# Kernel tuning notes

Measured on AMD Instinct MI355X. Metric: run time of the kernel, lower is better.

The kernel has to match this reference:

```python
"""One inference step of a hybrid diffusion / flow-matching backbone (DEPTH layers), run for two request groups with shared weights.

Each layer: adaLN modulation from SiLU(cond) (cond = c for latent tokens, c_ctx for context tokens) ->
pre-RMSNorm -> ONE combined input projection whose columns are partitioned among four parallel mixers
(A: bidirectional chunkwise retention, B: bidirectional RG-LRU after a centred width-4 depthwise conv,
 C: windowed GQA with per-head sink logit + QK-norm + 2-D axial rotary on latents,
 D: bidirectional S5 complex-diagonal SSM + GLU) plus per-branch gate logits -> each branch projected to
D_MODEL -> per-channel sigmoid-gated sum -> one output projection -> gated residual;
then pre-RMSNorm + adaLN -> squared-ReLU MLP -> gated residual.
Context tokens read only context tokens; latent tokens read all context tokens (softmax: context keys in the
same softmax; scans: each direction starts from that direction's final context state).

Inputs:
  x_prompt (BATCH, SEQ, D_MODEL)        context tokens of new requests (group i)
  x_sample (DEC_BATCH, DEC_SEQ, D_MODEL) noisy latent tokens on a GRID_W-wide grid (group ii)
  cache_attn_k, cache_attn_v (DEC_BATCH, DEPTH, PAST_LEN, ATT_KV_HEADS, HEAD_DIM)
  state_ret   (DEC_BATCH, DEPTH, 2, RET_HEADS, RET_DK, RET_DV)   [2 = forward, backward]
  state_lru   (DEC_BATCH, DEPTH, 2, LRU_WIDTH)
  state_ssm_re, state_ssm_im (DEC_BATCH, DEPTH, 2, SSM_GROUPS, SSM_STATE)
  c (DEC_BATCH, D_MODEL), c_ctx (D_MODEL,), then per-layer weights stacked on a leading DEPTH axis.
Outputs (tuple):
  y_prompt (BATCH, SEQ, D_MODEL), y_sample (DEC_BATCH, DEC_SEQ, D_MODEL),
  new_attn_k, new_attn_v (BATCH, DEPTH, SEQ, ATT_KV_HEADS, HEAD_DIM),
  new_ret (BATCH, DEPTH, 2, RET_HEADS, RET_DK, RET_DV), new_lru (BATCH, DEPTH, 2, LRU_WIDTH),
  new_ssm_re, new_ssm_im (BATCH, DEPTH, 2, SSM_GROUPS, SSM_STATE)
"""
import math
import jax, jax.numpy as jnp
from jax import lax
import numpy as np

D_MODEL = 2048
BATCH = 32
SEQ = 256
DEPTH = 4
DEC_BATCH = 8
DEC_SEQ = 2048
PAST_LEN = 256

GRID_W = 64
BLOCK = 128
EPS = 1e-6
NEG_INF = -1e30
RET_HEADS = 4
RET_DK = 128
RET_DV = 128
RET_WIDTH = RET_HEADS * RET_DV
LRU_WIDTH = 512
LRU_BLOCKS = 4
LRU_BLOCK_DIM = LRU_WIDTH // LRU_BLOCKS
CONV_W = 4
CONV_LEFT = 2
LRU_C = 8.0
ATT_Q_HEADS = 4
ATT_KV_HEADS = 2
ATT_GROUP = ATT_Q_HEADS // ATT_KV_HEADS
HEAD_DIM = 128
WINDOW = 128
ROPE_BASE = 10000.0
SSM_WIDTH = 512
SSM_GROUP = 16
SSM_GROUPS = SSM_WIDTH // SSM_GROUP
SSM_STATE = 64
N_BRANCH = 4
BRANCH_WIDTH = 512
D_FF = 4 * D_MODEL
IN_SIZES = (RET_WIDTH, RET_WIDTH, RET_WIDTH, RET_WIDTH, LRU_WIDTH, LRU_WIDTH,
            ATT_Q_HEADS * HEAD_DIM, ATT_KV_HEADS * HEAD_DIM, ATT_KV_HEADS * HEAD_DIM,
            SSM_WIDTH, N_BRANCH * D_MODEL)
IN_TOTAL = 4 * RET_WIDTH + 2 * LRU_WIDTH + (ATT_Q_HEADS + 2 * ATT_KV_HEADS) * HEAD_DIM + SSM_WIDTH + N_BRANCH * D_MODEL


def rms_norm(x, g):
    xf = x.astype(jnp.float32)
    y = xf * lax.rsqrt(jnp.mean(xf * xf, axis=-1, keepdims=True) + EPS)
    return (y * g.astype(jnp.float32)).astype(x.dtype)


def linear_scan(a, b, h0):
    b = b.at[:, 0].add(a[:, 0] * h0)
    def comb(l, r):
        return (l[0] * r[0], r[0] * l[1] + r[1])
    _, h = lax.associative_scan(comb, (a, b), axis=1)
    return h


def retention_scan(q, k, v, log_gamma, s0):
    B_, L = q.shape[:2]
    n = L // BLOCK
    qc = q.reshape(B_, n, BLOCK, RET_HEADS, RET_DK)
    kc = k.reshape(B_, n, BLOCK, RET_HEADS, RET_DK)
    vc = v.reshape(B_, n, BLOCK, RET_HEADS, RET_DV)
    idx = jnp.arange(BLOCK, dtype=jnp.float32)
    rel = idx[:, None] - idx[None, :]
    decay = jnp.where(rel >= 0, jnp.exp(jnp.maximum(rel, 0.0)[None] * log_gamma[:, None, None]), 0.0)
    scores = jnp.einsum('bnihd,bnjhd->bnhij', qc, kc) * decay
    intra = jnp.einsum('bnhij,bnjhe->bnihe', scores, vc)
    w_end = jnp.exp((BLOCK - 1 - idx)[:, None] * log_gamma[None, :])
    kv = jnp.einsum('bnjhd,bnjhe->bnhde', kc * w_end[..., None], vc)
    chunk_decay = jnp.exp(BLOCK * log_gamma)[:, None, None]
    def step(s, kv_n):
        return chunk_decay * s + kv_n, s
    s_last, s_in = lax.scan(step, s0, jnp.moveaxis(kv, 1, 0))
    w_in = jnp.exp((idx + 1)[:, None] * log_gamma[None, :])
    cross = jnp.einsum('bnihd,bnhde->bnihe', qc * w_in[..., None], jnp.moveaxis(s_in, 0, 1))
    return (intra + cross).reshape(B_, L, RET_HEADS, RET_DV), s_last


def retention(q, k, v, g, decay_logit, gn_gain, s0):
    B_, L, _ = q.shape
    f32 = jnp.float32
    q = q.astype(f32).reshape(B_, L, RET_HEADS, RET_DK) * RET_DK ** -0.5
    k = k.astype(f32).reshape(B_, L, RET_HEADS, RET_DK)
    v = v.astype(f32).reshape(B_, L, RET_HEADS, RET_DV)
    log_gamma = -jax.nn.softplus(-decay_logit.astype(f32))
    o_f, s_f = retention_scan(q, k, v, log_gamma[0], s0[:, 0])
    o_b, s_b = retention_scan(jnp.flip(q, 1), jnp.flip(k, 1), jnp.flip(v, 1), log_gamma[1], s0[:, 1])
    o = o_f + jnp.flip(o_b, 1)
    mu = jnp.mean(o, axis=-1, keepdims=True)
    var = jnp.mean(jnp.square(o - mu), axis=-1, keepdims=True)
    o = ((o - mu) * lax.rsqrt(var + EPS)).reshape(B_, L, RET_WIDTH) * gn_gain.astype(f32)
    return jax.nn.silu(g.astype(f32)) * o, jnp.stack([s_f, s_b], axis=1)


def centred_conv(x, w, b):
    L = x.shape[1]
    xp = jnp.pad(x, ((0, 0), (CONV_LEFT, CONV_W - 1 - CONV_LEFT), (0, 0)))
    return sum(xp[:, j:j + L] * w[j] for j in range(CONV_W)) + b


def rglru_scan(x, w_a, b_a, w_x, b_x, lam, h0):
    B_, L, _ = x.shape
    xb = x.reshape(B_, L, LRU_BLOCKS, LRU_BLOCK_DIM)
    r = jax.nn.sigmoid(jnp.einsum('blnd,nde->blne', xb, w_a).reshape(B_, L, LRU_WIDTH) + b_a)
    i = jax.nn.sigmoid(jnp.einsum('blnd,nde->blne', xb, w_x).reshape(B_, L, LRU_WIDTH) + b_x)
    log_a = -LRU_C * r * jax.nn.softplus(-lam.astype(jnp.float32))
    a = jnp.exp(log_a)
    b = jnp.sqrt(-jnp.expm1(2.0 * log_a)) * (i * x)
    return linear_scan(a, b, h0)


def rglru_mixer(x, gate, p, s0):
    xc = centred_conv(x, p['lru_conv_w'], p['lru_conv_b']).astype(jnp.float32)
    outs, finals = [], []
    for d in range(2):
        xd = xc if d == 0 else jnp.flip(xc, 1)
        h = rglru_scan(xd, p['lru_wa'][d], p['lru_ba'][d], p['lru_wx'][d], p['lru_bx'][d], p['lru_lambda'][d], s0[:, d])
        finals.append(h[:, -1])
        outs.append(h if d == 0 else jnp.flip(h, 1))
    y = jax.nn.gelu(gate.astype(jnp.float32)) * (outs[0] + outs[1])
    return y, jnp.stack(finals, axis=1)


def axial_rope(x):
    L = x.shape[1]
    t = jnp.arange(L)
    row = (t // GRID_W).astype(jnp.float32)
    col = (t % GRID_W).astype(jnp.float32)
    n_pairs = HEAD_DIM // 4
    freqs = ROPE_BASE ** (-jnp.arange(n_pairs, dtype=jnp.float32) / n_pairs)
    ang = jnp.concatenate([row[:, None] * freqs, col[:, None] * freqs], axis=-1)
    cos = jnp.cos(ang)[None, :, None, :].astype(x.dtype)
    sin = jnp.sin(ang)[None, :, None, :].astype(x.dtype)
    x1, x2 = x[..., :HEAD_DIM // 2], x[..., HEAD_DIM // 2:]
    return jnp.concatenate([x1 * cos - x2 * sin, x2 * cos + x1 * sin], axis=-1)


def sink_attend(q, k, v, sink, mask):
    s = jnp.einsum('bqkgd,bskd->bkgqs', q, k).astype(jnp.float32) * HEAD_DIM ** -0.5
    if mask is not None:
        s = jnp.where(mask, s, NEG_INF)
    snk = sink.astype(jnp.float32)[None, :, :, None, None]
    m = jnp.maximum(jnp.max(s, axis=-1, keepdims=True), snk)
    pr = jnp.exp(s - m)
    denom = jnp.sum(pr, axis=-1, keepdims=True) + jnp.exp(snk - m)
    return jnp.einsum('bkgqs,bskd->bqkgd', (pr / denom).astype(v.dtype), v)


def context_attention(q, k, v, sink):
    B_, L = q.shape[:2]
    n = L // BLOCK
    qb = jnp.moveaxis(q.reshape(B_, n, BLOCK, ATT_KV_HEADS, ATT_GROUP, HEAD_DIM), 1, 0)
    snk = sink.reshape(ATT_KV_HEADS, ATT_GROUP)
    out = lax.map(lambda qi: sink_attend(qi, k, v, snk, None), qb)
    return jnp.moveaxis(out, 0, 1).reshape(B_, L, ATT_Q_HEADS * HEAD_DIM)


def latent_attention(q, k, v, ck, cv, sink):
    B_, L = q.shape[:2]
    n = L // BLOCK
    P = ck.shape[1]
    qg = q.reshape(B_, L, ATT_KV_HEADS, ATT_GROUP, HEAD_DIM)
    pad = ((0, 0), (BLOCK, BLOCK), (0, 0), (0, 0))
    kp, vp = jnp.pad(k, pad), jnp.pad(v, pad)
    snk = sink.reshape(ATT_KV_HEADS, ATT_GROUP)
    off = jnp.arange(BLOCK)[:, None] - jnp.arange(3 * BLOCK)[None, :] + BLOCK
    ctx_mask = jnp.ones((BLOCK, P), dtype=bool)
    def blk(i):
        start = i * BLOCK
        qi = lax.dynamic_slice_in_dim(qg, start, BLOCK, axis=1)
        ki = lax.dynamic_slice_in_dim(kp, start, 3 * BLOCK, axis=1)
        vi = lax.dynamic_slice_in_dim(vp, start, 3 * BLOCK, axis=1)
        kpos = start - BLOCK + jnp.arange(3 * BLOCK)
        band = (jnp.abs(off) <= WINDOW) & ((kpos >= 0) & (kpos < L))[None, :]
        mask = jnp.concatenate([band, ctx_mask], axis=1)
        return sink_attend(qi, jnp.concatenate([ki, ck], axis=1), jnp.concatenate([vi, cv], axis=1), snk, mask)
    out = lax.map(blk, jnp.arange(n))
    return jnp.moveaxis(out, 0, 1).reshape(B_, L, ATT_Q_HEADS * HEAD_DIM)


def s5_scan(u, a_re, a_im, log_dt, b_re, b_im, c_re, c_im, h0):
    f32 = jnp.float32
    B_, L, _ = u.shape
    lam = lax.complex(a_re.astype(f32), a_im.astype(f32))
    dt = jnp.exp(log_dt.astype(f32))[:, None]
    a_bar = jnp.exp(lam * dt)
    b_bar = ((a_bar - 1.0) / lam)[..., None] * lax.complex(b_re.astype(f32), b_im.astype(f32))
    ug = u.reshape(B_, L, SSM_GROUPS, SSM_GROUP).astype(jnp.complex64)
    bu = jnp.einsum('blgc,gpc->blgp', ug, b_bar)
    a_seq = jnp.broadcast_to(a_bar, (1, L, SSM_GROUPS, SSM_STATE))
    h = linear_scan(a_seq, bu, h0)
    y = jnp.einsum('blgp,gcp->blgc', h, lax.complex(c_re.astype(f32), c_im.astype(f32))).real
    return y.reshape(B_, L, SSM_WIDTH), h[:, -1]


def s5_mixer(u, p, s0):
    f32 = jnp.float32
    uf = u.astype(f32)
    outs, finals = [], []
    for d in range(2):
        ud = uf if d == 0 else jnp.flip(uf, 1)
        y, hl = s5_scan(ud, p['ssm_a_re'][d], p['ssm_a_im'][d], p['ssm_log_dt'][d], p['ssm_b_re'][d],
                        p['ssm_b_im'][d], p['ssm_c_re'][d], p['ssm_c_im'][d], s0[:, d])
        finals.append(hl)
        outs.append(y if d == 0 else jnp.flip(y, 1))
    y = jax.nn.gelu(outs[0] + outs[1] + p['ssm_d'].astype(f32) * uf)
    out = y * jax.nn.sigmoid(y @ p['ssm_w_glu'].astype(f32) + p['ssm_b_glu'].astype(f32))
    return out, jnp.stack(finals, axis=1)


def token_mixers(h, p, ctx_cache):
    f32 = jnp.float32
    B_, L, _ = h.shape
    is_ctx = ctx_cache is None
    offs = [int(o) for o in np.cumsum(IN_SIZES)[:-1]]
    rq, rk, rv, rg, lx, lgate, aq, ak, av, su, gates = jnp.split(h @ p['w_in'], offs, axis=-1)
    if is_ctx:
        s_ret0 = jnp.zeros((B_, 2, RET_HEADS, RET_DK, RET_DV), f32)
        s_lru0 = jnp.zeros((B_, 2, LRU_WIDTH), f32)
        s_ssm0 = jnp.zeros((B_, 2, SSM_GROUPS, SSM_STATE), jnp.complex64)
    else:
        ck, cv, s_ret0, s_lru0, s_re0, s_im0 = ctx_cache
        s_ret0 = s_ret0.astype(f32)
        s_lru0 = s_lru0.astype(f32)
        s_ssm0 = lax.complex(s_re0.astype(f32), s_im0.astype(f32))
    o_ret, s_ret = retention(rq, rk, rv, rg, p['ret_decay_logit'], p['ret_gn'], s_ret0)
    o_lru, s_lru = rglru_mixer(lx, lgate, p, s_lru0)
    q = rms_norm(aq.reshape(B_, L, ATT_Q_HEADS, HEAD_DIM), p['att_q_norm'])
    k = rms_norm(ak.reshape(B_, L, ATT_KV_HEADS, HEAD_DIM), p['att_k_norm'])
    v = av.reshape(B_, L, ATT_KV_HEADS, HEAD_DIM)
    if is_ctx:
        o_att = context_attention(q, k, v, p['att_sink'])
    else:
        o_att = latent_attention(axial_rope(q), axial_rope(k), v, ck.astype(k.dtype), cv.astype(v.dtype), p['att_sink'])
    o_ssm, s_ssm = s5_mixer(su, p, s_ssm0)
    g = gates.reshape(B_, L, N_BRANCH, D_MODEL)
    merged = 0.0
    for n_b, o_b in enumerate((o_ret, o_lru, o_att, o_ssm)):
        merged = merged + jax.nn.sigmoid(g[:, :, n_b]) * (o_b.astype(h.dtype) @ p['w_br'][n_b])
    out = merged @ p['w_out']
    if is_ctx:
        return out, (k, v, s_ret, s_lru, s_ssm.real, s_ssm.imag)
    return out, None


def trunk_layer(x, cond, p, ctx_cache):
    mod = jax.nn.silu(cond) @ p['w_mod'] + p['b_mod']
    sh1, sc1, g1, sh2, sc2, g2 = jnp.split(mod[:, None, :], 6, axis=-1)
    h = rms_norm(x, p['norm1']) * (1.0 + sc1) + sh1
    out, st = token_mixers(h, p, ctx_cache)
    x = x + g1 * out
    h = rms_norm(x, p['norm2']) * (1.0 + sc2) + sh2
    f = jnp.square(jax.nn.relu(h @ p['w_ff1'])) @ p['w_ff2']
    return x + g2 * f, st


def setup_inputs(seed: int = 0) -> dict:
    key = jax.random.key(seed)
    keys = iter(jax.random.split(key, 64))
    f32 = jnp.float32
    def nrm(shape, scale):
        return jax.random.normal(next(keys), shape, f32) * scale
    def unif(shape, lo, hi):
        return jax.random.uniform(next(keys), shape, f32, lo, hi)
    gam = 1.0 - 2.0 ** (-5.0 - jnp.arange(RET_HEADS, dtype=f32))
    a0 = unif((DEPTH, 2, LRU_WIDTH), 0.9, 0.999)
    return {
        'x_prompt': nrm((BATCH, SEQ, D_MODEL), 1.0),
        'x_sample': nrm((DEC_BATCH, DEC_SEQ, D_MODEL), 1.0),
        'cache_attn_k': nrm((DEC_BATCH, DEPTH, PAST_LEN, ATT_KV_HEADS, HEAD_DIM), 1.0),
        'cache_attn_v': nrm((DEC_BATCH, DEPTH, PAST_LEN, ATT_KV_HEADS, HEAD_DIM), 1.0),
        'state_ret': nrm((DEC_BATCH, DEPTH, 2, RET_HEADS, RET_DK, RET_DV), 1.0),
        'state_lru': nrm((DEC_BATCH, DEPTH, 2, LRU_WIDTH), 0.5),
        'state_ssm_re': nrm((DEC_BATCH, DEPTH, 2, SSM_GROUPS, SSM_STATE), 0.1),
        'state_ssm_im': nrm((DEC_BATCH, DEPTH, 2, SSM_GROUPS, SSM_STATE), 0.1),
        'c': nrm((DEC_BATCH, D_MODEL), 1.0),
        'c_ctx': nrm((D_MODEL,), 1.0),
        'w_mod': nrm((DEPTH, D_MODEL, 6 * D_MODEL), 0.5 * D_MODEL ** -0.5),
        'b_mod': nrm((DEPTH, 6 * D_MODEL), 0.02),
        'norm1': 1.0 + nrm((DEPTH, D_MODEL), 0.02),
        'w_in': nrm((DEPTH, D_MODEL, IN_TOTAL), D_MODEL ** -0.5),
        'ret_decay_logit': jnp.log(gam / (1.0 - gam)) + nrm((DEPTH, 2, RET_HEADS), 0.1),
        'ret_gn': 1.0 + nrm((DEPTH, RET_WIDTH), 0.02),
        'lru_conv_w': nrm((DEPTH, CONV_W, LRU_WIDTH), CONV_W ** -0.5),
        'lru_conv_b': nrm((DEPTH, LRU_WIDTH), 0.02),
        'lru_wa': nrm((DEPTH, 2, LRU_BLOCKS, LRU_BLOCK_DIM, LRU_BLOCK_DIM), LRU_BLOCK_DIM ** -0.5),
        'lru_ba': nrm((DEPTH, 2, LRU_WIDTH), 0.02),
        'lru_wx': nrm((DEPTH, 2, LRU_BLOCKS, LRU_BLOCK_DIM, LRU_BLOCK_DIM), LRU_BLOCK_DIM ** -0.5),
        'lru_bx': nrm((DEPTH, 2, LRU_WIDTH), 0.02),
        'lru_lambda': jnp.log(a0 / (1.0 - a0)),
        'att_q_norm': 1.0 + nrm((DEPTH, HEAD_DIM), 0.02),
        'att_k_norm': 1.0 + nrm((DEPTH, HEAD_DIM), 0.02),
        'att_sink': nrm((DEPTH, ATT_Q_HEADS), 0.5),
        'ssm_a_re': -0.5 + nrm((DEPTH, 2, SSM_GROUPS, SSM_STATE), 0.01),
        'ssm_a_im': math.pi * jnp.arange(SSM_STATE, dtype=f32) + nrm((DEPTH, 2, SSM_GROUPS, SSM_STATE), 0.01),
        'ssm_log_dt': unif((DEPTH, 2, SSM_GROUPS), math.log(1e-3), math.log(1e-1)),
        'ssm_b_re': nrm((DEPTH, 2, SSM_GROUPS, SSM_STATE, SSM_GROUP), (2 * SSM_GROUP) ** -0.5),
        'ssm_b_im': nrm((DEPTH, 2, SSM_GROUPS, SSM_STATE, SSM_GROUP), (2 * SSM_GROUP) ** -0.5),
        'ssm_c_re': nrm((DEPTH, 2, SSM_GROUPS, SSM_GROUP, SSM_STATE), SSM_STATE ** -0.5),
        'ssm_c_im': nrm((DEPTH, 2, SSM_GROUPS, SSM_GROUP, SSM_STATE), SSM_STATE ** -0.5),
        'ssm_d': nrm((DEPTH, SSM_WIDTH), 1.0),
        'ssm_w_glu': nrm((DEPTH, SSM_WIDTH, SSM_WIDTH), SSM_WIDTH ** -0.5),
        'ssm_b_glu': nrm((DEPTH, SSM_WIDTH), 0.02),
        'w_br': nrm((DEPTH, N_BRANCH, BRANCH_WIDTH, D_MODEL), BRANCH_WIDTH ** -0.5),
        'w_out': nrm((DEPTH, D_MODEL, D_MODEL), D_MODEL ** -0.5),
        'norm2': 1.0 + nrm((DEPTH, D_MODEL), 0.02),
        'w_ff1': nrm((DEPTH, D_MODEL, D_FF), D_MODEL ** -0.5),
        'w_ff2': nrm((DEPTH, D_FF, D_MODEL), D_FF ** -0.5),
    }


def reference(x_prompt, x_sample, cache_attn_k, cache_attn_v, state_ret, state_lru, state_ssm_re, state_ssm_im,
              c, c_ctx, w_mod, b_mod, norm1, w_in, ret_decay_logit, ret_gn, lru_conv_w, lru_conv_b,
              lru_wa, lru_ba, lru_wx, lru_bx, lru_lambda, att_q_norm, att_k_norm, att_sink,
              ssm_a_re, ssm_a_im, ssm_log_dt, ssm_b_re, ssm_b_im, ssm_c_re, ssm_c_im, ssm_d,
              ssm_w_glu, ssm_b_glu, w_br, w_out, norm2, w_ff1, w_ff2):
    y_prompt, y_sample = x_prompt, x_sample
    cond_ctx = c_ctx[None, :]
    ks, vs, rets, lrus, sres, sims = [], [], [], [], [], []
    for l in range(DEPTH):
        p = {
            'w_mod': w_mod[l], 'b_mod': b_mod[l], 'norm1': norm1[l], 'w_in': w_in[l],
            'ret_decay_logit': ret_decay_logit[l], 'ret_gn': ret_gn[l],
            'lru_conv_w': lru_conv_w[l], 'lru_conv_b': lru_conv_b[l], 'lru_wa': lru_wa[l], 'lru_ba': lru_ba[l],
            'lru_wx': lru_wx[l], 'lru_bx': lru_bx[l], 'lru_lambda': lru_lambda[l],
            'att_q_norm': att_q_norm[l], 'att_k_norm': att_k_norm[l], 'att_sink': att_sink[l],
            'ssm_a_re': ssm_a_re[l], 'ssm_a_im': ssm_a_im[l], 'ssm_log_dt': ssm_log_dt[l],
            'ssm_b_re': ssm_b_re[l], 'ssm_b_im': ssm_b_im[l], 'ssm_c_re': ssm_c_re[l], 'ssm_c_im': ssm_c_im[l],
            'ssm_d': ssm_d[l], 'ssm_w_glu': ssm_w_glu[l], 'ssm_b_glu': ssm_b_glu[l],
            'w_br': w_br[l], 'w_out': w_out[l], 'norm2': norm2[l], 'w_ff1': w_ff1[l], 'w_ff2': w_ff2[l],
        }
        y_prompt, st = trunk_layer(y_prompt, cond_ctx, p, None)
        ks.append(st[0]); vs.append(st[1]); rets.append(st[2]); lrus.append(st[3]); sres.append(st[4]); sims.append(st[5])
        cache_l = (cache_attn_k[:, l], cache_attn_v[:, l], state_ret[:, l], state_lru[:, l],
                   state_ssm_re[:, l], state_ssm_im[:, l])
        y_sample, _ = trunk_layer(y_sample, c, p, cache_l)
    new_attn_k = jnp.stack(ks, axis=1)
    new_attn_v = jnp.stack(vs, axis=1)
    new_ret = jnp.stack(rets, axis=1)
    new_lru = jnp.stack(lrus, axis=1)
    new_ssm_re = jnp.stack(sres, axis=1)
    new_ssm_im = jnp.stack(sims, axis=1)
    return (y_prompt, y_sample, new_attn_k, new_attn_v, new_ret, new_lru, new_ssm_re, new_ssm_im)
```

## Files before the change

### kernel.hip

```cpp
#include <hip/hip_runtime.h>
#include <cstdio>
#include <cstdint>

#define LAS __attribute__((address_space(3)))
typedef unsigned short bf16_t;
typedef short bf16x8 __attribute__((ext_vector_type(8)));
typedef short s16x4 __attribute__((ext_vector_type(4)));
typedef float f32x4 __attribute__((ext_vector_type(4)));
typedef float f32x2 __attribute__((ext_vector_type(2)));
typedef unsigned u32x4 __attribute__((ext_vector_type(4)));
typedef unsigned u32x2 __attribute__((ext_vector_type(2)));

namespace pg8 {
constexpr int BM = 256, BK = 64, HALF = 128, HTB = HALF * BK * 2, STAGE_BYTES = 8 * HTB, NXCD = 8, WGM = 8;
__host__ __device__ __forceinline__ int lds_byte(int r, int c) { const int st = (r >> 4) * 2 + (c >> 5), rr = r & 15, cc = c & 31, ob = rr * 64 + cc * 2; return st * 1024 + (ob ^ (((ob >> 9) & 1) << 5)); }
__host__ __device__ __forceinline__ void stage_rc(int b, int& R, int& C) { const int st = b / 1024, sb = b % 1024, swz = sb ^ (((sb >> 9) & 1) << 5); R = (st >> 1) * 16 + swz / 64; C = (st & 1) * 32 + (swz % 64) / 2; }
__host__ __device__ __forceinline__ int perm32(int rho) { const int n = rho >> 4, i = rho & 15; return 8 * (i >> 2) + 4 * n + (i & 3); }
struct Unit { int pm, pn; };
struct Gemm { const bf16_t* A; const bf16_t* Bt; int M, N, K, lda, ldb, a_grp, a_gstride; };
struct StaticOrder {
    int nM, nN, nwg, G, c;
    __host__ __device__ void init(int M, int N, int G_, int c_) { nM = M / BM; nN = N / BM; nwg = nM * nN; G = G_; c = c_; }
    __host__ __device__ bool next(int i, Unit& u) const {
        const long L = (long)i * G + c; if (L >= nwg) return false;
        int wgid = (int)L; { const int q = nwg / NXCD, r = nwg % NXCD, xcd = wgid % NXCD, off = wgid / NXCD; wgid = (xcd < r ? xcd * (q + 1) : r * (q + 1) + (xcd - r) * q) + off; }
        const int nig = WGM * nN, gid = wgid / nig, fm = gid * WGM, gsz = (nM - fm) < WGM ? (nM - fm) : WGM;
        u.pm = fm + ((wgid % nig) % gsz); u.pn = (wgid % nig) / gsz; return true;
    }
};
__device__ __forceinline__ unsigned cvt_pk_bf16(float lo, float hi) { unsigned r; asm volatile("v_cvt_pk_bf16_f32 %0, %1, %2" : "=v"(r) : "v"(lo), "v"(hi)); return r; }

template <class Epi>
__device__ __forceinline__ void gemm_phase(LAS unsigned char* lds, const Gemm g, const StaticOrder& S, const Epi& E) {
    int tid = threadIdx.x; asm volatile("" : "+v"(tid)); const int wid = __builtin_amdgcn_readfirstlane(tid >> 6), lane = tid & 63, wr = wid >> 2, wc = wid & 3, fr = lane & 15, fq = lane >> 4;
    const int K = g.K, nt = K / BK;
    unsigned voffA[2], voffB[2];
#pragma unroll
    for (int i = 0; i < 2; ++i) { int R, C; stage_rc(tid * 16 + i * 8192, R, C); const int Rb = Epi::PERM ? ((R & ~31) + perm32(R & 31)) : R;
        voffA[i] = (unsigned)(R * g.lda + C) * 2u; voffB[i] = (unsigned)(Rb * g.ldb + C) * 2u; }
    const size_t kstep = (size_t)(BK * 2);
    const size_t hsA = (size_t)HALF * g.lda * 2, hsB = (size_t)HALF * g.ldb * 2;
    const unsigned ldsw = (unsigned)wid * 1024u;
    const int aoff = lds_byte(wr * 64 + fr, fq * 8), boff = lds_byte(wc * 32 + fr, fq * 8);
#define PG8_SA(b, h) (((b) * 2 + (h)) * HTB)
#define PG8_SB(b, h) ((4 + (b) * 2 + (h)) * HTB)
#define PG8_STAGE(bufoff, gbase, voff) do { _Pragma("unroll") for (int _i = 0; _i < 2; ++_i) \
        __builtin_amdgcn_global_load_lds((const unsigned*)((const char*)(gbase) + (voff)[_i]), (LAS unsigned*)(lds + (bufoff) + ldsw + _i * 8192), 16, 0, 0); } while (0)
#define PG8_LDA(dst, b, h) do { _Pragma("unroll") for (int m = 0; m < 4; ++m) _Pragma("unroll") for (int k = 0; k < 2; ++k) dst[m][k] = *(const LAS bf16x8*)(lds + PG8_SA(b, h) + aoff + m * 2048 + k * 1024); } while (0)
#define PG8_LDB(dst, b, h) do { _Pragma("unroll") for (int n = 0; n < 2; ++n) _Pragma("unroll") for (int k = 0; k < 2; ++k) dst[n][k] = *(const LAS bf16x8*)(lds + PG8_SB(b, h) + boff + n * 2048 + k * 1024); } while (0)
#define PG8_MMA(ai, bj, At, Bt) do { __builtin_amdgcn_s_setprio(1); _Pragma("unroll") for (int m = 0; m < 4; ++m) _Pragma("unroll") for (int n = 0; n < 2; ++n) _Pragma("unroll") for (int k = 0; k < 2; ++k) \
        acc[ai][bj][m][n] = __builtin_amdgcn_mfma_f32_16x16x32_bf16(Bt[n][k], At[m][k], acc[ai][bj][m][n], 0, 0, 0); __builtin_amdgcn_s_setprio(0); } while (0)
#define PG8_WAIT_V(n) asm volatile("s_waitcnt vmcnt(" #n ")" ::: "memory")
#define PG8_WAIT_L(n) asm volatile("s_waitcnt lgkmcnt(" #n ")" ::: "memory")
#define PG8_BAR __builtin_amdgcn_s_barrier()
#define PG8_SCHED __builtin_amdgcn_sched_barrier(0)
#define PG8_UA(u) ((const char*)g.A + (size_t)(u).pm * 2 * hsA + (size_t)(((u).pn / g.a_grp) * g.a_gstride) * 2)
#define PG8_UB(u) ((const char*)g.Bt + (size_t)(u).pn * 2 * hsB)
    Unit cur, nxt; int ui = 0;
    if (!S.next(0, cur)) return;
    f32x4 acc[2][2][4][2];
#pragma unroll
    for (int a = 0; a < 2; ++a)
#pragma unroll
        for (int b = 0; b < 2; ++b)
#pragma unroll
            for (int m = 0; m < 4; ++m)
#pragma unroll
                for (int n = 0; n < 2; ++n) acc[a][b][m][n] = (f32x4){0.f, 0.f, 0.f, 0.f};
    bf16x8 At[4][2], B0[2][2], B1[2][2];
    const char* cA = PG8_UA(cur); const char* cB = PG8_UB(cur);
    PG8_STAGE(PG8_SB(0, 0), cB, voffB); PG8_STAGE(PG8_SB(0, 1), cB + hsB, voffB); PG8_STAGE(PG8_SA(0, 0), cA, voffA); PG8_STAGE(PG8_SA(0, 1), cA + hsA, voffA);
    if (wr == 1) PG8_BAR;
    PG8_WAIT_V(2); PG8_BAR;
    PG8_STAGE(PG8_SB(1, 0), cB + kstep, voffB); PG8_STAGE(PG8_SA(1, 0), cA + kstep, voffA); PG8_STAGE(PG8_SB(1, 1), cB + hsB + kstep, voffB);
    PG8_WAIT_V(6); PG8_BAR;
    for (;;) {
        const bool has_next = S.next(ui + 1, nxt);
        const char* nA = has_next ? PG8_UA(nxt) : cA; const char* nB = has_next ? PG8_UB(nxt) : cB;
        for (int t = 0; t < nt; t += 2) {
            const bool last = (t == nt - 2);
            const char* a1 = cA + (size_t)(t + 1) * kstep;
            const char* a2 = last ? nA : cA + (size_t)(t + 2) * kstep; const char* b2 = last ? nB : cB + (size_t)(t + 2) * kstep;
            const char* a3 = a2 + kstep; const char* b3 = b2 + kstep;
            PG8_LDB(B0, 0, 0); PG8_LDB(B1, 0, 1); PG8_SCHED; PG8_LDA(At, 0, 0); PG8_STAGE(PG8_SA(1, 1), a1 + hsA, voffA);
            PG8_WAIT_V(8); PG8_WAIT_L(0); PG8_BAR; PG8_MMA(0, 0, At, B0); PG8_MMA(0, 1, At, B1); PG8_BAR; PG8_SCHED;
            PG8_LDA(At, 0, 1); PG8_STAGE(PG8_SB(0, 0), b2, voffB); PG8_STAGE(PG8_SB(0, 1), b2 + hsB, voffB); PG8_STAGE(PG8_SA(0, 0), a2, voffA);
            PG8_WAIT_V(8); PG8_WAIT_L(0); PG8_BAR; PG8_MMA(1, 0, At, B0); PG8_MMA(1, 1, At, B1); PG8_BAR; PG8_SCHED;
            PG8_LDB(B0, 1, 0); PG8_LDB(B1, 1, 1); PG8_SCHED; PG8_LDA(At, 1, 0); PG8_STAGE(PG8_SA(0, 1), a2 + hsA, voffA);
            PG8_WAIT_V(8); PG8_WAIT_L(0); PG8_BAR; PG8_MMA(0, 0, At, B0); PG8_MMA(0, 1, At, B1); PG8_BAR; PG8_SCHED;
            PG8_LDA(At, 1, 1); PG8_STAGE(PG8_SB(1, 0), b3, voffB); PG8_STAGE(PG8_SB(1, 1), b3 + hsB, voffB); PG8_STAGE(PG8_SA(1, 0), a3, voffA);
            PG8_WAIT_V(8); PG8_WAIT_L(0); PG8_BAR; PG8_MMA(1, 0, At, B0); PG8_MMA(1, 1, At, B1); PG8_BAR; PG8_SCHED;
        }
        if (wr == 0) PG8_BAR;
        E(acc, cur, wr, wc, fr, fq);
        if (!has_next) break;
#pragma unroll
        for (int a = 0; a < 2; ++a)
#pragma unroll
            for (int b = 0; b < 2; ++b)
#pragma unroll
                for (int m = 0; m < 4; ++m)
#pragma unroll
                    for (int n = 0; n < 2; ++n) acc[a][b][m][n] = (f32x4){0.f, 0.f, 0.f, 0.f};
        cur = nxt; cA = nA; cB = nB; ++ui;
        if (wr == 1) PG8_BAR;
    }
    PG8_WAIT_V(0);
    PG8_BAR;
#undef PG8_SA
#undef PG8_SB
#undef PG8_STAGE
#undef PG8_LDA
#undef PG8_LDB
#undef PG8_MMA
#undef PG8_WAIT_V
#undef PG8_WAIT_L
#undef PG8_BAR
#undef PG8_SCHED
#undef PG8_UA
#undef PG8_UB
}
}
#define XB_TMO      128
#define XB_XCNT(j)  (256  + 64 * (j))
#define XB_XSUB(j)  (1280 + 64 * (j))
#define XB_XGEN(j)  (2304 + 64 * (j))
#define XB_TOP      3328
#define XB_TOPGEN   3392
#define XCD_BAR_WORDS 3456
#define XB_SPIN_CAP (1u << 18)

__device__ __forceinline__ unsigned xb_ld(unsigned* p)              { return __hip_atomic_load(p, __ATOMIC_RELAXED, __HIP_MEMORY_SCOPE_AGENT); }
__device__ __forceinline__ unsigned xb_add(unsigned* p, unsigned v) { return __hip_atomic_fetch_add(p, v, __ATOMIC_RELAXED, __HIP_MEMORY_SCOPE_AGENT); }
__device__ __forceinline__ unsigned xb_xcc_id() { return (unsigned)__builtin_amdgcn_s_getreg((3 << 11) | 20) & 0xFu; }
#define XB_SPIN(cond, bar) do { unsigned _sp = 0; while (cond) { __builtin_amdgcn_s_sleep(1); \
    if ((++_sp & 255u) == 0u) { if (xb_ld(&(bar)[XB_TMO])) break; if (_sp > XB_SPIN_CAP) { atomicAdd(&(bar)[XB_TMO], 1u); break; } } } } while (0)

struct XcdBarrier {
    unsigned* bar; unsigned x;
    volatile LAS unsigned* st;
};

__device__ __forceinline__ XcdBarrier xcd_barrier_post(unsigned* bar, volatile LAS unsigned* st) {
    XcdBarrier b; b.bar = bar; b.x = xb_xcc_id(); b.st = st;
    if (threadIdx.x == 0) (void)xb_add(&bar[XB_XCNT(b.x)], 1u);
    return b;
}
__device__ __forceinline__ void xcd_barrier_complete(unsigned* bar, unsigned x, unsigned& nloc, unsigned& nx) {
    const unsigned G = gridDim.x * gridDim.y * gridDim.z;
    unsigned sum, cnt, mine, sp = 0u;
    for (;;) {
        sum = 0u; cnt = 0u; mine = 0u;
#pragma unroll
        for (unsigned j = 0; j < 16; ++j) { const unsigned c = xb_ld(&bar[XB_XCNT(j)]); sum += c; cnt += (c > 0u) ? 1u : 0u; mine = (j == x) ? c : mine; }
        if (sum == G) break;
        __builtin_amdgcn_s_sleep(1);
        if ((++sp & 255u) == 0u) { if (xb_ld(&bar[XB_TMO])) break; if (sp > XB_SPIN_CAP) { atomicAdd(&bar[XB_TMO], 1u); break; } }
    }
    nloc = mine > 0u ? mine : 1u; nx = cnt > 0u ? cnt : 1u;
}

__device__ __forceinline__ void xcd_barrier(const XcdBarrier& b) {
    asm volatile("s_waitcnt vmcnt(0)" ::: "memory");
    __syncthreads();
    if (threadIdx.x == 0) {
        unsigned* bar = b.bar;
        __builtin_amdgcn_s_waitcnt(0);
        unsigned nloc = b.st[0], nx = b.st[1];
        if (nloc == 0u) { xcd_barrier_complete(bar, b.x, nloc, nx); b.st[0] = nloc; b.st[1] = nx; }
        const unsigned old = xb_add(&bar[XB_XSUB(b.x)], 1u);
        const unsigned gen = old / nloc;
        if (old + 1u == (gen + 1u) * nloc) {
            __builtin_amdgcn_fence(__ATOMIC_RELEASE, "agent");
            asm volatile("s_waitcnt vmcnt(0)" ::: "memory");
            const unsigned og = xb_add(&bar[XB_TOP], 1u);
            const unsigned tg = og / nx;
            if (og + 1u == (tg + 1u) * nx) xb_add(&bar[XB_TOPGEN], 1u);
            else XB_SPIN(xb_ld(&bar[XB_TOPGEN]) == tg, bar);
            __builtin_amdgcn_fence(__ATOMIC_ACQUIRE, "agent");
            xb_add(&bar[XB_XGEN(b.x)], 1u);
            asm volatile("s_waitcnt vmcnt(0)" ::: "memory");
        } else {
            XB_SPIN(xb_ld(&bar[XB_XGEN(b.x)]) == gen, bar);
            __builtin_amdgcn_fence(__ATOMIC_ACQUIRE, "agent");
            asm volatile("s_waitcnt vmcnt(0)" ::: "memory");
        }
    }
    __syncthreads();
}

constexpr int D = 2048, MCTX = 8192, MLAT = 16384, MTOK = 24576, DEPTH = 4, DFF = 8192;
constexpr int NPROJ = 4608;
constexpr int C_RQ = 0, C_RK = 512, C_RV = 1024, C_RG = 1536, C_LX = 2048, C_LG = 2560, C_AQ = 3072, C_AK = 3584, C_AV = 3840, C_SU = 4096;
constexpr int NCHUNK16 = MTOK / 16;
constexpr int NCHUNK128 = MTOK / 128;
constexpr float EPS = 1e-6f, LOG2E = 1.4426950408889634f;
enum { I_XP = 0, I_XS, I_CK, I_CV, I_SRET, I_SLRU, I_SSRE, I_SSIM, I_C, I_CCTX, I_WMOD, I_BMOD, I_NORM1, I_WIN, I_RDEC, I_RGN, I_LCW, I_LCB, I_LWA, I_LBA, I_LWX, I_LBX, I_LLAM,
       I_QN, I_KN, I_SINK, I_SARE, I_SAIM, I_SLDT, I_SBRE, I_SBIM, I_SCRE, I_SCIM, I_SD, I_SWGLU, I_SBGLU, I_WBR, I_WOUT, I_NORM2, I_WFF1, I_WFF2, N_IN };
constexpr size_t O_YP = 0, O_YS = 16777216, O_NK = 50331648, O_NV = 58720256, O_NRET = 67108864, O_NLRU = 83886080, O_NSRE = 84017152, O_NSIM = 84541440, O_END = 85065728;
constexpr size_t MiB = 1u << 20;
constexpr size_t WS_CTL = 0, CTL_ZERO_BYTES = 1 * MiB;
constexpr size_t WS_MOD = 1 * MiB;
constexpr size_t WS_A16 = 3 * MiB;
constexpr size_t WS_SSMK = 4 * MiB;
constexpr size_t WS_SSMC = 20 * MiB;
constexpr size_t WS_SSMB = 36 * MiB;
constexpr size_t WS_WGLU = 52 * MiB;
constexpr size_t WS_WLRU = 54 * MiB;
constexpr size_t WS_WIN1 = 62 * MiB;
constexpr size_t WS_WGATE = 134 * MiB;
constexpr size_t WS_WBR = 262 * MiB;
constexpr size_t WS_WOUT = 294 * MiB;
constexpr size_t WS_WFF1 = 326 * MiB;
constexpr size_t WS_WFF2 = 454 * MiB;
constexpr size_t WS_H = 582 * MiB;
constexpr size_t WS_PROJ = 678 * MiB;
constexpr size_t WS_O = 894 * MiB;
constexpr size_t WS_P = 990 * MiB;
constexpr size_t WS_MG = 1374 * MiB;
constexpr size_t WS_END = 1470 * MiB;
constexpr size_t WS_XC = WS_P;
constexpr size_t WS_LA = WS_XC + 24 * MiB;
constexpr size_t WS_LB = WS_LA + 48 * MiB;
constexpr size_t WS_HF = WS_LB + 48 * MiB;
constexpr size_t WS_YS = WS_HF + 48 * MiB;
constexpr size_t WS_BU = WS_YS + 24 * MiB;
constexpr size_t WS_HS = WS_BU + 48 * MiB;
constexpr size_t WS_KV = WS_HS + 24 * MiB;
constexpr size_t WS_SIN = WS_KV + 96 * MiB;
static_assert(WS_SIN + 48 * MiB <= WS_END, "mixer temporaries fit");
constexpr int CW_BAR = 4096;
constexpr int LDS_BYTES = 147456, LDS_MISC = 143360;

typedef const float* fptr_t;
typedef __attribute__((address_space(4))) const fptr_t* tab_t;
__device__ __forceinline__ tab_t in_tab() { tab_t t = (tab_t)__builtin_amdgcn_kernarg_segment_ptr(); asm volatile("" : "+s"(t)); return t; }
#define INP(i) (in_tab()[i])
__device__ __forceinline__ float bf2f(unsigned short b) { return __uint_as_float(((unsigned)b) << 16); }
__device__ __forceinline__ float bflo(unsigned w) { return __uint_as_float(w << 16); }
__device__ __forceinline__ float bfhi(unsigned w) { return __uint_as_float(w & 0xffff0000u); }
__device__ __forceinline__ unsigned pk2(float lo, float hi) { return pg8::cvt_pk_bf16(lo, hi); }
__device__ __forceinline__ bf16x8 pack8(const f32x4 a, const f32x4 b) { u32x4 w; w.x = pk2(a[0], a[1]); w.y = pk2(a[2], a[3]); w.z = pk2(b[0], b[1]); w.w = pk2(b[2], b[3]); return __builtin_bit_cast(bf16x8, w); }
__device__ __forceinline__ float sigmoidf_(float x) { return __builtin_amdgcn_rcpf(1.0f + __builtin_amdgcn_exp2f(-x * LOG2E)); }
__device__ __forceinline__ float siluf_(float x) { return x * sigmoidf_(x); }
__device__ __forceinline__ float gelu_tanh(float x) {
    const float u = 0.7978845608028654f * (x + 0.044715f * x * x * x); return x * sigmoidf_(2.0f * u); }
__device__ __forceinline__ f32x4 mfma16(bf16x8 a, bf16x8 b, f32x4 c) { return __builtin_amdgcn_mfma_f32_16x16x32_bf16(a, b, c, 0, 0, 0); }
__device__ __forceinline__ bf16x8 frag_tr(const LAS unsigned char* img, int ldb, int klo, int khi, int n0, int lane) {
    const int q = (lane & 15) >> 2, p = lane & 3;
    const s16x4 lo = __builtin_amdgcn_ds_read_tr16_b64_v4i16((LAS s16x4*)(img + (klo + q) * ldb + (n0 + 4 * p) * 2));
    const s16x4 hi = __builtin_amdgcn_ds_read_tr16_b64_v4i16((LAS s16x4*)(img + (khi + q) * ldb + (n0 + 4 * p) * 2));
    return __builtin_shufflevector(lo, hi, 0, 1, 2, 3, 4, 5, 6, 7);
}
template <int R> __device__ __forceinline__ void stage_rows(LAS unsigned char* img, int ldl, const bf16_t* src, size_t ldg, int tid) {
#pragma unroll
    for (int c = tid; c < R * 16; c += 512) { const int row = c >> 4, ch = c & 15; *(LAS u32x4*)(img + row * ldl + ch * 16) = *(const u32x4*)(src + (size_t)row * ldg + ch * 8); }
}
__device__ __forceinline__ int mod_row(int pm) { return pm < 32 ? 0 : 1 + ((pm - 32) >> 3); }

struct EpiStore {
    static constexpr bool PERM = true;
    bf16_t* O; int ldc; int relu2;
    __device__ __forceinline__ void operator()(const f32x4 (&acc)[2][2][4][2], const pg8::Unit& u, int wr, int wc, int fr, int fq) const {
        const int row0 = u.pm * 256 + wr * 64 + fr, col0 = u.pn * 256 + wc * 32 + 8 * fq;
#pragma unroll
        for (int ai = 0; ai < 2; ++ai)
#pragma unroll
            for (int m = 0; m < 4; ++m) { bf16_t* rowp = O + (size_t)(row0 + ai * 128 + m * 16) * ldc + col0;
#pragma unroll
                for (int bj = 0; bj < 2; ++bj) { f32x4 v0 = acc[ai][bj][m][0], v1 = acc[ai][bj][m][1];
                    if (relu2) {
#pragma unroll
                        for (int j = 0; j < 4; ++j) { const float a = fmaxf(v0[j], 0.f), b = fmaxf(v1[j], 0.f); v0[j] = a * a; v1[j] = b * b; } }
                    u32x4 w; w.x = pk2(v0[0], v0[1]); w.y = pk2(v0[2], v0[3]); w.z = pk2(v1[0], v1[1]); w.w = pk2(v1[2], v1[3]);
                    *(u32x4*)(rowp + bj * 128) = w; } }
    }
};
struct EpiResid {
    static constexpr bool PERM = false;
    const float* X; float* Xo; const float* gmod;
    __device__ __forceinline__ void operator()(const f32x4 (&acc)[2][2][4][2], const pg8::Unit& u, int wr, int wc, int fr, int fq) const {
        const int row0 = u.pm * 256 + wr * 64 + fr, col0 = u.pn * 256 + wc * 32 + 4 * fq;
        const float* gp = gmod + (size_t)mod_row(u.pm) * 12288 + col0;
        f32x4 gv[2][2];
#pragma unroll
        for (int bj = 0; bj < 2; ++bj)
#pragma unroll
            for (int n = 0; n < 2; ++n) gv[bj][n] = *(const f32x4*)(gp + bj * 128 + n * 16);
#pragma unroll
        for (int ai = 0; ai < 2; ++ai)
#pragma unroll
            for (int m = 0; m < 4; ++m) { const size_t ro = (size_t)(row0 + ai * 128 + m * 16) * D + col0;
#pragma unroll
                for (int bj = 0; bj < 2; ++bj)
#pragma unroll
                    for (int n = 0; n < 2; ++n) { const size_t o = ro + bj * 128 + n * 16; *(f32x4*)(Xo + o) = *(const f32x4*)(X + o) + gv[bj][n] * acc[ai][bj][m][n]; } }
    }
};
struct EpiGate {
    static constexpr bool PERM = false;
    const bf16_t* P; bf16_t* MG;
    __device__ __forceinline__ void operator()(const f32x4 (&acc)[2][2][4][2], const pg8::Unit& u, int wr, int wc, int fr, int fq) const {
        const int row0 = u.pm * 256 + wr * 64 + fr, ch0 = u.pn * 64 + wc * 16 + 4 * fq;
#pragma unroll
        for (int ai = 0; ai < 2; ++ai)
#pragma unroll
            for (int m = 0; m < 4; ++m) { const size_t row = (size_t)(row0 + ai * 128 + m * 16);
                f32x4 s = (f32x4){0.f, 0.f, 0.f, 0.f};
#pragma unroll
                for (int b = 0; b < 4; ++b) { const u32x2 pw = *(const u32x2*)(P + row * 8192 + b * 2048 + ch0); const f32x4 a = acc[ai][b >> 1][m][b & 1];
                    s[0] += sigmoidf_(a[0]) * bflo(pw.x); s[1] += sigmoidf_(a[1]) * bfhi(pw.x); s[2] += sigmoidf_(a[2]) * bflo(pw.y); s[3] += sigmoidf_(a[3]) * bfhi(pw.y); }
                u32x2 w; w.x = pk2(s[0], s[1]); w.y = pk2(s[2], s[3]); *(u32x2*)(MG + row * D + ch0) = w; }
    }
};
struct EpiLru {
    static constexpr bool PERM = true;
    const bf16_t* XC; bf16_t* LA; bf16_t* LB; const float* ba; const float* bx; const float* lam;
    __device__ __forceinline__ void operator()(const f32x4 (&acc)[2][2][4][2], const pg8::Unit& u, int wr, int wc, int fr, int fq) const {
        const int row0 = u.pm * 256 + wr * 64 + fr, d = u.pn >> 2, ch0 = (u.pn & 3) * 128 + wc * 32 + 8 * fq;
        float bav[8], bxv[8], spv[8];
#pragma unroll
        for (int e = 0; e < 8; ++e) { bav[e] = ba[d * 512 + ch0 + e]; bxv[e] = bx[d * 512 + ch0 + e]; spv[e] = -8.0f * LOG2E * log1pf(__expf(-lam[d * 512 + ch0 + e])); }
#pragma unroll
        for (int ai = 0; ai < 2; ++ai)
#pragma unroll
            for (int m = 0; m < 4; ++m) { const size_t row = (size_t)(row0 + ai * 128 + m * 16);
                const u32x4 xw = *(const u32x4*)(XC + row * 512 + ch0);
                float xv[8] = {bflo(xw.x), bfhi(xw.x), bflo(xw.y), bfhi(xw.y), bflo(xw.z), bfhi(xw.z), bflo(xw.w), bfhi(xw.w)};
                float la[8], lb[8];
#pragma unroll
                for (int e = 0; e < 8; ++e) { const float r = sigmoidf_(acc[ai][0][m][e >> 2][e & 3] + bav[e]), ig = sigmoidf_(acc[ai][1][m][e >> 2][e & 3] + bxv[e]);
                    const float l2 = r * spv[e], a = __builtin_amdgcn_exp2f(l2); la[e] = l2; lb[e] = sqrtf(fmaxf(1.0f - a * a, 0.f)) * ig * xv[e]; }
                u32x4 w; w.x = pk2(la[0], la[1]); w.y = pk2(la[2], la[3]); w.z = pk2(la[4], la[5]); w.w = pk2(la[6], la[7]);
                *(u32x4*)(LA + row * 1024 + d * 512 + ch0) = w;
                w.x = pk2(lb[0], lb[1]); w.y = pk2(lb[2], lb[3]); w.z = pk2(lb[4], lb[5]); w.w = pk2(lb[6], lb[7]);
                *(u32x4*)(LB + row * 1024 + d * 512 + ch0) = w; }
    }
};
struct EpiGlu {
    static constexpr bool PERM = true;
    const bf16_t* YS; bf16_t* O; const float* bg;
    __device__ __forceinline__ void operator()(const f32x4 (&acc)[2][2][4][2], const pg8::Unit& u, int wr, int wc, int fr, int fq) const {
        const int row0 = u.pm * 256 + wr * 64 + fr, col0 = u.pn * 256 + wc * 32 + 8 * fq;
#pragma unroll
        for (int ai = 0; ai < 2; ++ai)
#pragma unroll
            for (int m = 0; m < 4; ++m) { const size_t row = (size_t)(row0 + ai * 128 + m * 16);
#pragma unroll
                for (int bj = 0; bj < 2; ++bj) { const int col = col0 + bj * 128;
                    const u32x4 yw = *(const u32x4*)(YS + row * 512 + col);
                    const float yv[8] = {bflo(yw.x), bfhi(yw.x), bflo(yw.y), bfhi(yw.y), bflo(yw.z), bfhi(yw.z), bflo(yw.w), bfhi(yw.w)};
                    float o[8];
#pragma unroll
                    for (int e = 0; e < 8; ++e) o[e] = yv[e] * sigmoidf_(acc[ai][bj][m][e >> 2][e & 3] + bg[col + e]);
                    u32x4 w; w.x = pk2(o[0], o[1]); w.y = pk2(o[2], o[3]); w.z = pk2(o[4], o[5]); w.w = pk2(o[6], o[7]);
                    *(u32x4*)(O + row * D + 1536 + col) = w; } }
    }
};

template <int MODE> __device__ __forceinline__ int src_col(int n_out, int coloff) {
    if (MODE == 0) return coloff + n_out;
    const int pn = n_out >> 8, c = n_out & 255, b = 2 * (c >> 7) + ((c >> 4) & 1), chl = 16 * ((c >> 5) & 3) + (c & 15);
    return coloff + b * 2048 + pn * 64 + chl;
}
template <int MODE> __device__ __forceinline__ void tr_item(const float* W, int ldsrc, int coloff, int K, bf16_t* WT, int row_off, int nblk, LAS float* scr, int item, int lane) {
    const int kb = item / nblk, nb = item % nblk, k0 = 64 * kb, n0 = 32 * nb;
    const int col = src_col<MODE>(n0 + (lane & 31), coloff);
#pragma unroll
    for (int i = 0; i < 32; ++i) { const int kk = 2 * i + (lane >> 5); scr[kk * 33 + (lane & 31)] = W[(size_t)(k0 + kk) * ldsrc + col]; }
    asm volatile("s_waitcnt lgkmcnt(0)" ::: "memory");
    const int c = lane & 7;
#pragma unroll
    for (int j = 0; j < 4; ++j) { const int n = (lane >> 3) + 8 * j; const LAS float* s = scr + (8 * c) * 33 + n;
        u32x4 o; o.x = pk2(s[0 * 33], s[1 * 33]); o.y = pk2(s[2 * 33], s[3 * 33]); o.z = pk2(s[4 * 33], s[5 * 33]); o.w = pk2(s[6 * 33], s[7 * 33]);
        *(u32x4*)(WT + (size_t)(row_off + n0 + n) * K + k0 + 8 * c) = o; }
    asm volatile("s_waitcnt lgkmcnt(0)" ::: "memory");
}
__device__ __forceinline__ void prologue_weights(tab_t in, unsigned char* ws, LAS unsigned char* lds, int gw, int NGW, int wave, int lane) {
    LAS float* scr = (LAS float*)(lds + wave * 16384);
    constexpr int I1 = 32 * 144, I2 = 32 * 256, I3 = 8 * 64, I4 = 32 * 64, I5 = 32 * 256, I6 = 128 * 64, I7 = 8 * 16;
    constexpr int PER = I1 + I2 + 4 * I3 + I4 + I5 + I6 + I7;
    for (int it = gw; it < DEPTH * PER; it += NGW) {
        const int l = it / PER; int r = it % PER;
        if (r < I1) { tr_item<0>(in[I_WIN] + (size_t)l * 2048 * 12800, 12800, 0, 2048, (bf16_t*)(ws + WS_WIN1) + (size_t)l * 4608 * 2048, 0, 144, scr, r, lane); continue; } r -= I1;
        if (r < I2) { tr_item<1>(in[I_WIN] + (size_t)l * 2048 * 12800, 12800, 4608, 2048, (bf16_t*)(ws + WS_WGATE) + (size_t)l * 8192 * 2048, 0, 256, scr, r, lane); continue; } r -= I2;
        if (r < 4 * I3) { const int b = r / I3; tr_item<0>(in[I_WBR] + (size_t)(l * 4 + b) * 512 * 2048, 2048, 0, 512, (bf16_t*)(ws + WS_WBR) + (size_t)l * 8192 * 512, b * 2048, 64, scr, r % I3, lane); continue; } r -= 4 * I3;
        if (r < I4) { tr_item<0>(in[I_WOUT] + (size_t)l * 2048 * 2048, 2048, 0, 2048, (bf16_t*)(ws + WS_WOUT) + (size_t)l * 2048 * 2048, 0, 64, scr, r, lane); continue; } r -= I4;
        if (r < I5) { tr_item<0>(in[I_WFF1] + (size_t)l * 2048 * 8192, 8192, 0, 2048, (bf16_t*)(ws + WS_WFF1) + (size_t)l * 8192 * 2048, 0, 256, scr, r, lane); continue; } r -= I5;
        if (r < I6) { tr_item<0>(in[I_WFF2] + (size_t)l * 8192 * 2048, 2048, 0, 8192, (bf16_t*)(ws + WS_WFF2) + (size_t)l * 2048 * 8192, 0, 64, scr, r, lane); continue; } r -= I6;
        tr_item<0>(in[I_SWGLU] + (size_t)l * 512 * 512, 512, 0, 512, (bf16_t*)(ws + WS_WGLU) + (size_t)l * 512 * 512, 0, 16, scr, r, lane);
    }
}
__device__ __forceinline__ void prologue_lru_w(tab_t in, unsigned char* ws, int gtid, int NT) {
    bf16_t* WL = (bf16_t*)(ws + WS_WLRU);
    for (int idx = gtid; idx < DEPTH * 2048 * 64; idx += NT) {
        const int kc = idx & 63, rr = (idx >> 6) & 2047, l = idx >> 17;
        const int pn = rr >> 8, d = pn >> 2, nb = pn & 3, c = rr & 255, gate = c >> 7, cc = c & 127;
        u32x4 o = (u32x4){0u, 0u, 0u, 0u};
        if ((kc >> 4) == nb) { const float* src = (gate ? in[I_LWX] : in[I_LWA]) + ((size_t)((l * 2 + d) * 4 + nb) * 128 + (kc & 15) * 8) * 128 + cc;
            o.x = pk2(src[0], src[128]); o.y = pk2(src[256], src[384]); o.z = pk2(src[512], src[640]); o.w = pk2(src[768], src[896]); }
        *(u32x4*)(WL + ((size_t)l * 2048 + rr) * 512 + kc * 8) = o;
    }
}
__device__ __forceinline__ void prologue_mod(tab_t in, unsigned char* ws, LAS unsigned char* lds, int bid, int G, int tid, int wave, int lane) {
    LAS float* sc = (LAS float*)lds;
    LAS float* red = (LAS float*)(lds + 73728);
    for (int i = tid; i < 9 * 2048; i += 512) { const int r = i >> 11, k = i & 2047; const float v = r == 0 ? in[I_CCTX][k] : in[I_C][(r - 1) * 2048 + k]; sc[i] = siluf_(v); }
    __syncthreads();
    float* MOD = (float*)(ws + WS_MOD);
    for (int it = bid; it < DEPTH * 192; it += G) {
        const int l = it / 192, cb = it % 192, col = cb * 64 + lane, kbase = wave * 256;
        const float* w = in[I_WMOD] + ((size_t)l * 2048 + kbase) * 12288 + col;
        float acc[9];
#pragma unroll
        for (int r = 0; r < 9; ++r) acc[r] = 0.f;
#pragma unroll 4
        for (int k = 0; k < 256; k += 4) {
            const float w0 = w[(size_t)k * 12288], w1 = w[(size_t)(k + 1) * 12288], w2 = w[(size_t)(k + 2) * 12288], w3 = w[(size_t)(k + 3) * 12288];
#pragma unroll
            for (int r = 0; r < 9; ++r) { const f32x4 s4 = *(const LAS f32x4*)(sc + r * 2048 + kbase + k); acc[r] += s4[0] * w0 + s4[1] * w1 + s4[2] * w2 + s4[3] * w3; }
        }
#pragma unroll
        for (int r = 0; r < 9; ++r) red[(wave * 9 + r) * 64 + lane] = acc[r];
        __syncthreads();
        for (int i = tid; i < 576; i += 512) { const int r = i >> 6, cl = i & 63; float s = in[I_BMOD][l * 12288 + cb * 64 + cl];
#pragma unroll
            for (int w8 = 0; w8 < 8; ++w8) s += red[(w8 * 9 + r) * 64 + cl];
            MOD[(size_t)(l * 9 + r) * 12288 + cb * 64 + cl] = s; }
        __syncthreads();
    }
}
__device__ __forceinline__ void cpow(float are, float aim, float dt, float tau, float& re, float& im) {
    const float mag = __expf(are * dt * tau); float rev = aim * dt * tau * 0.15915494309189535f; rev -= rintf(rev);
    re = mag * __builtin_amdgcn_cosf(rev); im = mag * __builtin_amdgcn_sinf(rev);
}
__device__ __forceinline__ void prologue_ssm(tab_t in, unsigned char* ws, LAS unsigned char* lds, int bid, int G, int tid) {
    LAS float* pw = (LAS float*)lds;
    LAS float* bb = pw + 2 * 17 * 64 * 2;
    LAS float* cc = bb + 2 * 64 * 16 * 2;
    LAS float* kf = cc + 2 * 16 * 64 * 2;
    LAS float* cf = kf + 2 * 16 * 256;
    for (int un = bid; un < DEPTH * 32; un += G) {
        const int l = un >> 5, g = un & 31;
        __syncthreads();
        if (tid < 128) { const int d = tid >> 6, p = tid & 63; const int ix = ((l * 2 + d) * 32 + g) * 64 + p;
            const float are = in[I_SARE][ix], aim = in[I_SAIM][ix], dt = __expf(in[I_SLDT][(l * 2 + d) * 32 + g]);
            for (int tau = 0; tau <= 16; ++tau) { float re, im; cpow(are, aim, dt, (float)tau, re, im); pw[((d * 17 + tau) * 64 + p) * 2] = re; pw[((d * 17 + tau) * 64 + p) * 2 + 1] = im;
                if (tau == 16) { float* A16 = (float*)(ws + WS_A16); A16[ix * 2] = re; A16[ix * 2 + 1] = im; }
                if (tau == 1) { const float zr = re - 1.0f, zi = im, den = 1.0f / (are * are + aim * aim); cf[(d * 64 + p) * 2] = (zr * are + zi * aim) * den; cf[(d * 64 + p) * 2 + 1] = (zi * are - zr * aim) * den; } }
        }
        __syncthreads();
        for (int i = tid; i < 2048; i += 512) { const int d = i >> 10, p = (i >> 4) & 63, c = i & 15;
            const size_t bix = ((size_t)((l * 2 + d) * 32 + g) * 64 + p) * 16 + c; const float br = in[I_SBRE][bix], bi = in[I_SBIM][bix], fr = cf[(d * 64 + p) * 2], fi = cf[(d * 64 + p) * 2 + 1];
            bb[i * 2] = fr * br - fi * bi; bb[i * 2 + 1] = fr * bi + fi * br;
            const int c2 = (i >> 6) & 15, p2 = i & 63; const size_t cix = ((size_t)((l * 2 + d) * 32 + g) * 16 + c2) * 64 + p2;
            cc[i * 2] = in[I_SCRE][cix]; cc[i * 2 + 1] = in[I_SCIM][cix]; }
        __syncthreads();
        for (int i = tid; i < 8192; i += 512) { const int d = i >> 12, tau = (i >> 8) & 15, c = (i >> 4) & 15, c2 = i & 15; float s = 0.f;
            for (int p = 0; p < 64; ++p) { const float cr = cc[((d * 16 + c) * 64 + p) * 2], ci = cc[((d * 16 + c) * 64 + p) * 2 + 1], ar = pw[((d * 17 + tau) * 64 + p) * 2], ai = pw[((d * 17 + tau) * 64 + p) * 2 + 1];
                const float wr = cr * ar - ci * ai, wi = cr * ai + ci * ar; s += wr * bb[((d * 64 + p) * 16 + c2) * 2] - wi * bb[((d * 64 + p) * 16 + c2) * 2 + 1]; }
            kf[i] = s; }
        __syncthreads();
        bf16_t* KM = (bf16_t*)(ws + WS_SSMK) + (size_t)(l * 32 + g) * 65536;
        bf16_t* CM = (bf16_t*)(ws + WS_SSMC) + (size_t)(l * 32 + g) * 65536;
        bf16_t* BMp = (bf16_t*)(ws + WS_SSMB) + (size_t)(l * 32 + g) * 65536;
        for (int i = tid; i < 32768; i += 512) {
            const int row = i >> 7, col = (i & 127) * 2;
            float v[2], w[2], z[2];
#pragma unroll
            for (int e = 0; e < 2; ++e) { const int cl = col + e;
                { const int t = row >> 4, c = row & 15, s = cl >> 4, c2 = cl & 15; float x = 0.f;
                  if (s <= t) x += kf[(0 * 16 + (t - s)) * 256 + c * 16 + c2];
                  if (s >= t) x += kf[(1 * 16 + (s - t)) * 256 + c * 16 + c2];
                  if (s == t && c == c2) x += in[I_SD][l * 512 + g * 16 + c];
                  v[e] = x; }
                { const int t = row >> 4, c = row & 15, d = cl >> 7, im = (cl >> 6) & 1, p = cl & 63, tau = d == 0 ? t + 1 : 16 - t;
                  const float cr = cc[((d * 16 + c) * 64 + p) * 2], ci = cc[((d * 16 + c) * 64 + p) * 2 + 1], ar = pw[((d * 17 + tau) * 64 + p) * 2], ai = pw[((d * 17 + tau) * 64 + p) * 2 + 1];
                  w[e] = im ? -(cr * ai + ci * ar) : (cr * ar - ci * ai); }
                { const int d = row >> 7, im = (row >> 6) & 1, p = row & 63, s = cl >> 4, c2 = cl & 15, tau = d == 0 ? 15 - s : s;
                  const float ar = pw[((d * 17 + tau) * 64 + p) * 2], ai = pw[((d * 17 + tau) * 64 + p) * 2 + 1], br = bb[((d * 64 + p) * 16 + c2) * 2], bi = bb[((d * 64 + p) * 16 + c2) * 2 + 1];
                  z[e] = im ? (ar * bi + ai * br) : (ar * br - ai * bi); } }
            *(unsigned*)(KM + (size_t)row * 256 + col) = pk2(v[0], v[1]);
            *(unsigned*)(CM + (size_t)row * 256 + col) = pk2(w[0], w[1]);
            *(unsigned*)(BMp + (size_t)row * 256 + col) = pk2(z[0], z[1]);
        }
    }
    __syncthreads();
}
__device__ __forceinline__ void norm_phase(const float* xp, const float* xs, float* X, bool first, const float* gain, const float* modl, int sh_idx, int sc_idx, bf16_t* H, int gw, int NGW, int lane) {
    for (int row = gw; row < MTOK; row += NGW) {
        const float* src = first ? (row < MCTX ? xp + (size_t)row * D : xs + (size_t)(row - MCTX) * D) : X + (size_t)row * D;
        f32x4 v[8]; float ss = 0.f;
#pragma unroll
        for (int j = 0; j < 8; ++j) { v[j] = *(const f32x4*)(src + 4 * (lane + 64 * j)); ss += (v[j][0] * v[j][0] + v[j][1] * v[j][1]) + (v[j][2] * v[j][2] + v[j][3] * v[j][3]); }
#pragma unroll
        for (int o = 1; o < 64; o <<= 1) ss += __shfl_xor(ss, o);
        const float rstd = rsqrtf(ss * (1.0f / D) + EPS);
        const int r = row < MCTX ? 0 : 1 + ((row - MCTX) >> 11);
        const float* mp = modl + (size_t)r * 12288;
#pragma unroll
        for (int j = 0; j < 8; ++j) { const int col = 4 * (lane + 64 * j);
            const f32x4 g4 = *(const f32x4*)(gain + col), sc4 = *(const f32x4*)(mp + sc_idx * 2048 + col), sh4 = *(const f32x4*)(mp + sh_idx * 2048 + col);
            const f32x4 y = v[j] * rstd * g4 * (sc4 + 1.0f) + sh4;
            u32x2 w; w.x = pk2(y[0], y[1]); w.y = pk2(y[2], y[3]); *(u32x2*)(H + (size_t)row * D + col) = w;
            if (first) *(f32x4*)(X + (size_t)row * D + col) = v[j]; }
    }
}

__device__ __forceinline__ void m1_attn_prep(bf16_t* PROJ, const float* qn, const float* kn, float* out, int l, int gtid, int NT) {
    for (int idx = gtid; idx < MTOK * 128; idx += NT) {
        const int part = idx & 15, hs = (idx >> 4) & 7, row = idx >> 7; const bool ctx = row < MCTX;
        if (hs >= 6 && !ctx) continue;
        const int col = (hs < 4 ? C_AQ + hs * 128 : hs < 6 ? C_AK + (hs - 4) * 128 : C_AV + (hs - 6) * 128) + part * 8;
        bf16_t* p = PROJ + (size_t)row * NPROJ + col;
        const u32x4 w = *(const u32x4*)p;
        float x[8] = {bflo(w.x), bfhi(w.x), bflo(w.y), bfhi(w.y), bflo(w.z), bfhi(w.z), bflo(w.w), bfhi(w.w)};
        if (hs >= 6) { float* o = out + O_NV + ((size_t)((row >> 8) * 4 + l) * 256 + (row & 255)) * 256 + (hs - 6) * 128 + part * 8;
            *(f32x4*)o = (f32x4){x[0], x[1], x[2], x[3]}; *(f32x4*)(o + 4) = (f32x4){x[4], x[5], x[6], x[7]}; continue; }
        float ss = 0.f;
#pragma unroll
        for (int e = 0; e < 8; ++e) ss += x[e] * x[e];
        ss += __shfl_xor(ss, 1); ss += __shfl_xor(ss, 2); ss += __shfl_xor(ss, 4); ss += __shfl_xor(ss, 8);
        const float rstd = rsqrtf(ss * (1.0f / 128.0f) + EPS);
        const float* gn = (hs < 4 ? qn : kn) + part * 8;
#pragma unroll
        for (int e = 0; e < 8; ++e) x[e] = x[e] * rstd * gn[e];
        if (ctx) { if (hs >= 4) { float* o = out + O_NK + ((size_t)((row >> 8) * 4 + l) * 256 + (row & 255)) * 256 + (hs - 4) * 128 + part * 8;
                *(f32x4*)o = (f32x4){x[0], x[1], x[2], x[3]}; *(f32x4*)(o + 4) = (f32x4){x[4], x[5], x[6], x[7]}; } }
        else { const int t = (row - MCTX) & 2047; const float rp = (float)(t >> 6), cp = (float)(t & 63);
#pragma unroll
            for (int e = 0; e < 8; ++e) { const float other = __shfl_xor(x[e], 8); const int i = (part & 7) * 8 + e; const float pos = i < 32 ? rp : cp;
                float rev = pos * __builtin_amdgcn_exp2f(-(float)(i & 31) * 0.41524101186092029f) * 0.15915494309189535f; rev -= rintf(rev);
                const float cs = __builtin_amdgcn_cosf(rev), sn = __builtin_amdgcn_sinf(rev);
                x[e] = part < 8 ? x[e] * cs - other * sn : x[e] * cs + other * sn; } }
        u32x4 o; o.x = pk2(x[0], x[1]); o.y = pk2(x[2], x[3]); o.z = pk2(x[4], x[5]); o.w = pk2(x[6], x[7]);
        *(u32x4*)p = o;
    }
}
__device__ __forceinline__ void m1_lru_conv(const bf16_t* PROJ, bf16_t* XC, const float* cw, const float* cb, int gtid, int NT) {
    for (int idx = gtid; idx < MTOK * 64; idx += NT) {
        const int row = idx >> 6, c8 = (idx & 63) * 8;
        const int t = row < MCTX ? (row & 255) : ((row - MCTX) & 2047), L = row < MCTX ? 256 : 2048;
        float a[8];
#pragma unroll
        for (int e = 0; e < 8; ++e) a[e] = cb[c8 + e];
#pragma unroll
        for (int j = 0; j < 4; ++j) { const int tt = t - 2 + j;
            if (tt >= 0 && tt < L) { const u32x4 w = *(const u32x4*)(PROJ + (size_t)(row - 2 + j) * NPROJ + C_LX + c8);
                const float x[8] = {bflo(w.x), bfhi(w.x), bflo(w.y), bfhi(w.y), bflo(w.z), bfhi(w.z), bflo(w.w), bfhi(w.w)};
#pragma unroll
                for (int e = 0; e < 8; ++e) a[e] += cw[j * 512 + c8 + e] * x[e]; } }
        u32x4 o; o.x = pk2(a[0], a[1]); o.y = pk2(a[2], a[3]); o.z = pk2(a[4], a[5]); o.w = pk2(a[6], a[7]);
        *(u32x4*)(XC + (size_t)row * 512 + c8) = o;
    }
}
__device__ __forceinline__ void m1_ssm_bu(const bf16_t* PROJ, const bf16_t* BMl, float* BU, int unit, int wave, int lane) {
    const int g = unit >> 3, bt0 = (unit & 7) * 12, fr = lane & 15, G4 = lane >> 4;
    const bf16_t* BMg = BMl + (size_t)g * 65536;
    bf16x8 af[2][8];
#pragma unroll
    for (int qi = 0; qi < 2; ++qi)
#pragma unroll
        for (int ks = 0; ks < 8; ++ks) af[qi][ks] = *(const bf16x8*)(BMg + (size_t)((2 * wave + qi) * 16 + fr) * 256 + ks * 32 + G4 * 8);
    for (int bt = bt0; bt < bt0 + 12; ++bt) {
        const int chunk = bt * 16 + fr;
        const bf16_t* up = PROJ + (size_t)(chunk * 16 + (G4 >> 1)) * NPROJ + C_SU + 16 * g + 8 * (G4 & 1);
        f32x4 acc[2] = {(f32x4){0.f, 0.f, 0.f, 0.f}, (f32x4){0.f, 0.f, 0.f, 0.f}};
#pragma unroll
        for (int ks = 0; ks < 8; ++ks) { const bf16x8 b = *(const bf16x8*)(up + (size_t)(2 * ks) * NPROJ);
            acc[0] = mfma16(af[0][ks], b, acc[0]); acc[1] = mfma16(af[1][ks], b, acc[1]); }
#pragma unroll
        for (int qi = 0; qi < 2; ++qi) *(f32x4*)(BU + ((size_t)g * NCHUNK16 + chunk) * 256 + (2 * wave + qi) * 16 + 4 * G4) = acc[qi];
    }
}
__device__ __forceinline__ float ret_log2gamma(float logit) { return -log1pf(__expf(-logit)) * LOG2E; }
__device__ __forceinline__ void m1_ret_kv(const bf16_t* PROJ, float* KV, const float* decl, LAS unsigned char* lds, int unit, int tid, int wave, int lane) {
    const int cn = unit >> 2, hh = unit & 3, fr = lane & 15, G4 = lane >> 4;
    LAS unsigned char* Ks = lds; LAS unsigned char* Vf = lds + 128 * 288; LAS unsigned char* Vb = lds + 2 * 128 * 288;
    const float lgf = ret_log2gamma(decl[hh]), lgb = ret_log2gamma(decl[4 + hh]);
    const size_t row0 = (size_t)cn * 128;
    __syncthreads();
    stage_rows<128>(Ks, 288, PROJ + row0 * NPROJ + C_RK + hh * 128, NPROJ, tid);
#pragma unroll
    for (int c = tid; c < 128 * 16; c += 512) { const int j = c >> 4, ch = c & 15; const u32x4 w = *(const u32x4*)(PROJ + (row0 + j) * NPROJ + C_RV + hh * 128 + ch * 8);
        const float wf = __builtin_amdgcn_exp2f((float)(127 - j) * lgf), wb = __builtin_amdgcn_exp2f((float)j * lgb);
        const float x[8] = {bflo(w.x), bfhi(w.x), bflo(w.y), bfhi(w.y), bflo(w.z), bfhi(w.z), bflo(w.w), bfhi(w.w)};
        u32x4 o; o.x = pk2(x[0] * wf, x[1] * wf); o.y = pk2(x[2] * wf, x[3] * wf); o.z = pk2(x[4] * wf, x[5] * wf); o.w = pk2(x[6] * wf, x[7] * wf);
        *(LAS u32x4*)(Vf + j * 288 + ch * 16) = o;
        o.x = pk2(x[0] * wb, x[1] * wb); o.y = pk2(x[2] * wb, x[3] * wb); o.z = pk2(x[4] * wb, x[5] * wb); o.w = pk2(x[6] * wb, x[7] * wb);
        *(LAS u32x4*)(Vb + j * 288 + ch * 16) = o; }
    __syncthreads();
    f32x4 af[8], ab[8];
#pragma unroll
    for (int nt = 0; nt < 8; ++nt) { af[nt] = (f32x4){0.f, 0.f, 0.f, 0.f}; ab[nt] = (f32x4){0.f, 0.f, 0.f, 0.f}; }
#pragma unroll
    for (int ks = 0; ks < 4; ++ks) {
        const bf16x8 a = frag_tr(Ks, 288, 32 * ks + 8 * G4, 32 * ks + 8 * G4 + 4, 16 * wave, lane);
#pragma unroll
        for (int nt = 0; nt < 8; ++nt) { const bf16x8 bf = frag_tr(Vf, 288, 32 * ks + 8 * G4, 32 * ks + 8 * G4 + 4, 16 * nt, lane), bb = frag_tr(Vb, 288, 32 * ks + 8 * G4, 32 * ks + 8 * G4 + 4, 16 * nt, lane);
            af[nt] = mfma16(a, bf, af[nt]); ab[nt] = mfma16(a, bb, ab[nt]); }
    }
    float* base = KV + (size_t)((cn * 4 + hh) * 2) * 16384;
#pragma unroll
    for (int nt = 0; nt < 8; ++nt) { *(f32x4*)(base + (size_t)(16 * nt + fr) * 128 + 16 * wave + 4 * G4) = af[nt]; *(f32x4*)(base + 16384 + (size_t)(16 * nt + fr) * 128 + 16 * wave + 4 * G4) = ab[nt]; }
}

__device__ __forceinline__ void m2_attn_unit(const bf16_t* PROJ, const float* ck, const float* cv, bf16_t* O, const float* sink, LAS unsigned char* lds, int u, int l, int tid, int wave, int lane) {
    const int fr = lane & 15, G4 = lane >> 4;
    const bool lat = u >= 256; int seq, kvh, qb; size_t rbase;
    if (!lat) { seq = u >> 3; kvh = (u >> 2) & 1; qb = u & 3; rbase = (size_t)seq * 256; }
    else { const int v = u - 256; seq = v >> 6; kvh = (v >> 5) & 1; qb = v & 31; rbase = (size_t)MCTX + (size_t)seq * 2048; }
    const int head = 2 * kvh + (wave >> 2), qq = (wave & 3) * 16 + fr;
    LAS unsigned char* Ks = lds; LAS unsigned char* Vs = lds + 64 * 272;
    bf16x8 qf[4];
    { const bf16_t* qp = PROJ + (rbase + qb * 64 + qq) * NPROJ + C_AQ + head * 128 + G4 * 8;
#pragma unroll
      for (int ks = 0; ks < 4; ++ks) qf[ks] = *(const bf16x8*)(qp + ks * 32); }
    float mrun = sink[head] * LOG2E, lsum = G4 == 0 ? 1.0f : 0.0f;
    f32x4 oacc[8];
#pragma unroll
    for (int mt = 0; mt < 8; ++mt) oacc[mt] = (f32x4){0.f, 0.f, 0.f, 0.f};
    const float SC2 = 0.08838834764831845f * LOG2E;
    const int ntile = lat ? 9 : 4;
    for (int it = 0; it < ntile; ++it) {
        int kind = 0, mask = 0; size_t krow0 = 0; int p0 = 0;
        if (!lat) krow0 = rbase + 64 * it;
        else if (it < 5) { const int tb = qb - 2 + it; if (tb < 0 || tb >= 32) continue; krow0 = rbase + 64 * tb; mask = it == 0 ? 1 : it == 4 ? 2 : 0; }
        else { kind = 1; p0 = 64 * (it - 5); }
        __syncthreads();
        if (kind == 0) { stage_rows<64>(Ks, 272, PROJ + krow0 * NPROJ + C_AK + kvh * 128, NPROJ, tid); stage_rows<64>(Vs, 288, PROJ + krow0 * NPROJ + C_AV + kvh * 128, NPROJ, tid); }
        else {
#pragma unroll
            for (int c = tid; c < 64 * 16; c += 512) { const int j = c >> 4, ch = c & 15; const size_t off = ((size_t)((seq * 4 + l) * 256 + p0 + j)) * 256 + kvh * 128 + ch * 8;
                const f32x4 k0 = *(const f32x4*)(ck + off), k1 = *(const f32x4*)(ck + off + 4), v0 = *(const f32x4*)(cv + off), v1 = *(const f32x4*)(cv + off + 4);
                u32x4 o; o.x = pk2(k0[0], k0[1]); o.y = pk2(k0[2], k0[3]); o.z = pk2(k1[0], k1[1]); o.w = pk2(k1[2], k1[3]); *(LAS u32x4*)(Ks + j * 272 + ch * 16) = o;
                o.x = pk2(v0[0], v0[1]); o.y = pk2(v0[2], v0[3]); o.z = pk2(v1[0], v1[1]); o.w = pk2(v1[2], v1[3]); *(LAS u32x4*)(Vs + j * 288 + ch * 16) = o; } }
        __syncthreads();
        f32x4 sa[4];
#pragma unroll
        for (int nt = 0; nt < 4; ++nt) { sa[nt] = (f32x4){0.f, 0.f, 0.f, 0.f};
#pragma unroll
            for (int ks = 0; ks < 4; ++ks) sa[nt] = mfma16(*(const LAS bf16x8*)(Ks + (nt * 16 + fr) * 272 + (ks * 32 + G4 * 8) * 2), qf[ks], sa[nt]); }
        float tmax = -3.0e38f;
#pragma unroll
        for (int nt = 0; nt < 4; ++nt)
#pragma unroll
            for (int r = 0; r < 4; ++r) { const int jj = 16 * nt + 4 * G4 + r; float s = sa[nt][r] * SC2;
                if (mask == 1 && jj < qq) s = -3.0e38f; if (mask == 2 && jj > qq) s = -3.0e38f; sa[nt][r] = s; tmax = fmaxf(tmax, s); }
        tmax = fmaxf(tmax, __shfl_xor(tmax, 16)); tmax = fmaxf(tmax, __shfl_xor(tmax, 32));
        const float mnew = fmaxf(mrun, tmax), alpha = __builtin_amdgcn_exp2f(mrun - mnew); mrun = mnew;
        float ps = 0.f;
#pragma unroll
        for (int nt = 0; nt < 4; ++nt)
#pragma unroll
            for (int r = 0; r < 4; ++r) { const float p = __builtin_amdgcn_exp2f(sa[nt][r] - mnew); sa[nt][r] = p; ps += p; }
        lsum = lsum * alpha + ps;
        const bf16x8 pf0 = pack8(sa[0], sa[1]), pf1 = pack8(sa[2], sa[3]);
#pragma unroll
        for (int mt = 0; mt < 8; ++mt) { oacc[mt] = oacc[mt] * alpha;
            oacc[mt] = mfma16(frag_tr(Vs, 288, 4 * G4, 16 + 4 * G4, 16 * mt, lane), pf0, oacc[mt]);
            oacc[mt] = mfma16(frag_tr(Vs, 288, 32 + 4 * G4, 48 + 4 * G4, 16 * mt, lane), pf1, oacc[mt]); }
    }
    lsum += __shfl_xor(lsum, 16); lsum += __shfl_xor(lsum, 32);
    const float inv = 1.0f / lsum;
    bf16_t* op = O + (rbase + qb * 64 + qq) * D + 1024 + head * 128 + 4 * G4;
#pragma unroll
    for (int mt = 0; mt < 8; ++mt) { u32x2 w; w.x = pk2(oacc[mt][0] * inv, oacc[mt][1] * inv); w.y = pk2(oacc[mt][2] * inv, oacc[mt][3] * inv); *(u32x2*)(op + 16 * mt) = w; }
}
__device__ __forceinline__ void m2_ssm_scan(const float* BU, bf16_t* HS, const float* A16l, const float* sre, const float* sim, float* out, int l, int item, int tid) {
    const int seq = item >> 3, g = (item & 7) * 4 + (tid >> 7), c = tid & 127, dir = c >> 6, p = c & 63;
    const bool lat = seq >= 32; const int chunk0 = lat ? 512 + (seq - 32) * 128 : seq * 16, N = lat ? 128 : 16;
    const float ar = A16l[((dir * 32 + g) * 64 + p) * 2], ai = A16l[((dir * 32 + g) * 64 + p) * 2 + 1];
    float hr = 0.f, hi = 0.f;
    if (lat) { const size_t ix = ((size_t)(((seq - 32) * 4 + l) * 2 + dir) * 32 + g) * 64 + p; hr = sre[ix]; hi = sim[ix]; }
    const long step = dir == 0 ? 1 : -1; const int cfirst = chunk0 + (dir == 0 ? 0 : N - 1);
    const float* bp = BU + ((size_t)g * NCHUNK16 + cfirst) * 256 + dir * 128 + p;
    bf16_t* hp = HS + ((size_t)cfirst * 32 + g) * 256 + dir * 128 + p;
    for (int s0 = 0; s0 < N; s0 += 16) {
        float br[16], bi[16];
#pragma unroll
        for (int k = 0; k < 16; ++k) { br[k] = bp[(long)(s0 + k) * step * 256]; bi[k] = bp[(long)(s0 + k) * step * 256 + 64]; }
#pragma unroll
        for (int k = 0; k < 16; ++k) { bf16_t* h2 = hp + (long)(s0 + k) * step * 8192; h2[0] = (bf16_t)(pk2(hr, 0.f) & 0xffffu); h2[64] = (bf16_t)(pk2(hi, 0.f) & 0xffffu);
            const float nr = ar * hr - ai * hi + br[k], ni = ar * hi + ai * hr + bi[k]; hr = nr; hi = ni; }
    }
    if (!lat) { const size_t ix = ((size_t)((seq * 4 + l) * 2 + dir) * 32 + g) * 64 + p; out[O_NSRE + ix] = hr; out[O_NSIM + ix] = hi; }
}
template <int N> __device__ __forceinline__ f32x4 ret_scan_run(const float* KV, bf16_t* SIN, f32x4 S, float g128, int c0, int dir, size_t inner) {
    f32x4 kv[N];
#pragma unroll
    for (int st = 0; st < N; ++st) { const int cn = c0 + (dir == 0 ? st : N - 1 - st); kv[st] = *(const f32x4*)(KV + (size_t)cn * 131072 + inner); }
#pragma unroll
    for (int st = 0; st < N; ++st) { const int cn = c0 + (dir == 0 ? st : N - 1 - st); u32x2 w; w.x = pk2(S[0], S[1]); w.y = pk2(S[2], S[3]); *(u32x2*)(SIN + (size_t)cn * 131072 + inner) = w; S = S * g128 + kv[st]; }
    return S;
}
__device__ __forceinline__ void m2_ret_scan(const float* KV, bf16_t* SIN, const float* sret, const float* decl, float* out, int l, int gtid, int NT) {
    for (int idx = gtid; idx < 40 * 4 * 2 * 128 * 32; idx += NT) {
        const int dk4 = (idx & 31) * 4, dv = (idx >> 5) & 127, dir = (idx >> 12) & 1, hh = (idx >> 13) & 3, seq = idx >> 15;
        const bool lat = seq >= 32; const int c0 = lat ? 64 + (seq - 32) * 16 : seq * 2;
        const float g128 = __builtin_amdgcn_exp2f(128.0f * ret_log2gamma(decl[dir * 4 + hh]));
        const size_t inner = (size_t)(hh * 2 + dir) * 16384 + (size_t)dv * 128 + dk4;
        f32x4 S = (f32x4){0.f, 0.f, 0.f, 0.f};
        if (lat) { const float* sp = sret + ((size_t)((((seq - 32) * 4 + l) * 2 + dir) * 4 + hh) * 128 + dk4) * 128 + dv; S = (f32x4){sp[0], sp[128], sp[256], sp[384]};
            S = ret_scan_run<16>(KV, SIN, S, g128, c0, dir, inner); }
        else { S = ret_scan_run<2>(KV, SIN, S, g128, c0, dir, inner);
            float* op = out + O_NRET + ((size_t)(((seq * 4 + l) * 2 + dir) * 4 + hh) * 128 + dk4) * 128 + dv; op[0] = S[0]; op[128] = S[1]; op[256] = S[2]; op[384] = S[3]; }
    }
}

template <int T> __device__ __forceinline__ void lru_task(const bf16_t* LA, const bf16_t* LB, const bf16_t* PROJ, bf16_t* O, const float* slru, float* out, LAS unsigned char* lds, int l, bool lat, int seq, int cg, size_t rbase, int tid, int wave, int lane) {
    constexpr int TB = T < 16 ? T : 16;
    const int chl = lane & 15, seg = wave * 4 + (lane >> 4), ch = cg * 16 + chl;
    LAS float* sA = (LAS float*)lds;
    LAS float* sH = sA + 1024;
    LAS float* hl = (LAS float*)(lds + 8192) + tid;
    const bf16_t* pa = LA + (rbase + (size_t)seg * T) * 1024 + ch; const bf16_t* pb = LB + (rbase + (size_t)seg * T) * 1024 + ch;
    float As = 0.f, hf = 0.f, Ab = 0.f, hb = 0.f;
#pragma unroll 1
    for (int t0 = 0; t0 < T; t0 += TB) { unsigned short ra[TB], rb[TB]; const bf16_t* qa = pa + (size_t)t0 * 1024; const bf16_t* qb = pb + (size_t)t0 * 1024;
#pragma unroll
        for (int k = 0; k < TB; ++k) { ra[k] = qa[k * 1024]; rb[k] = qb[k * 1024]; }
#pragma unroll
        for (int k = 0; k < TB; ++k) { const float la = bf2f(ra[k]); hf = __builtin_amdgcn_exp2f(la) * hf + bf2f(rb[k]); As += la; } }
#pragma unroll 1
    for (int t0 = T - TB; t0 >= 0; t0 -= TB) { unsigned short ra[TB], rb[TB]; const bf16_t* qa = pa + (size_t)t0 * 1024 + 512; const bf16_t* qb = pb + (size_t)t0 * 1024 + 512;
#pragma unroll
        for (int k = 0; k < TB; ++k) { ra[k] = qa[k * 1024]; rb[k] = qb[k * 1024]; }
#pragma unroll
        for (int k = TB - 1; k >= 0; --k) { const float la = bf2f(ra[k]); hb = __builtin_amdgcn_exp2f(la) * hb + bf2f(rb[k]); Ab += la; } }
    __syncthreads();
    sA[seg * 16 + chl] = As; sH[seg * 16 + chl] = hf; sA[512 + seg * 16 + chl] = Ab; sH[512 + seg * 16 + chl] = hb;
    __syncthreads();
    float hinf = 0.f, hinb = 0.f;
    if (lat) { hinf = slru[(size_t)(((seq - 32) * 4 + l) * 2 + 0) * 512 + ch]; hinb = slru[(size_t)(((seq - 32) * 4 + l) * 2 + 1) * 512 + ch]; }
    for (int s = 0; s < seg; ++s) hinf = __builtin_amdgcn_exp2f(sA[s * 16 + chl]) * hinf + sH[s * 16 + chl];
    for (int s = 31; s > seg; --s) hinb = __builtin_amdgcn_exp2f(sA[512 + s * 16 + chl]) * hinb + sH[512 + s * 16 + chl];
    float h = hinf;
#pragma unroll 1
    for (int t0 = 0; t0 < T; t0 += TB) { unsigned short ra[TB], rb[TB]; const bf16_t* qa = pa + (size_t)t0 * 1024; const bf16_t* qb = pb + (size_t)t0 * 1024;
#pragma unroll
        for (int k = 0; k < TB; ++k) { ra[k] = qa[k * 1024]; rb[k] = qb[k * 1024]; }
#pragma unroll
        for (int k = 0; k < TB; ++k) { h = __builtin_amdgcn_exp2f(bf2f(ra[k])) * h + bf2f(rb[k]); hl[(t0 + k) * 512] = h; } }
    if (!lat && seg == 31) out[O_NLRU + (size_t)((seq * 4 + l) * 2 + 0) * 512 + ch] = h;
    h = hinb;
    const bf16_t* pg = PROJ + (rbase + (size_t)seg * T) * NPROJ + C_LG + ch; bf16_t* po = O + (rbase + (size_t)seg * T) * D + 512 + ch;
#pragma unroll 1
    for (int t0 = T - TB; t0 >= 0; t0 -= TB) { unsigned short ra[TB], rb[TB], rg[TB]; const bf16_t* qa = pa + (size_t)t0 * 1024 + 512; const bf16_t* qb = pb + (size_t)t0 * 1024 + 512; const bf16_t* qg = pg + (size_t)t0 * NPROJ; bf16_t* qo = po + (size_t)t0 * D;
#pragma unroll
        for (int k = 0; k < TB; ++k) { ra[k] = qa[k * 1024]; rb[k] = qb[k * 1024]; rg[k] = qg[k * NPROJ]; }
#pragma unroll
        for (int k = TB - 1; k >= 0; --k) { h = __builtin_amdgcn_exp2f(bf2f(ra[k])) * h + bf2f(rb[k]);
            const float y = gelu_tanh(bf2f(rg[k])) * (hl[(t0 + k) * 512] + h); qo[k * D] = (bf16_t)(pk2(y, 0.f) & 0xffffu); } }
    if (!lat && seg == 0) out[O_NLRU + (size_t)((seq * 4 + l) * 2 + 1) * 512 + ch] = h;
}
__device__ __forceinline__ void m3_lru_scan(const bf16_t* LA, const bf16_t* LB, const bf16_t* PROJ, bf16_t* O, const float* slru, float* out, LAS unsigned char* lds, int l, int task, int tid, int wave, int lane) {
    if (task < 256) { const int seq = 32 + (task >> 5); lru_task<64>(LA, LB, PROJ, O, slru, out, lds, l, true, seq, task & 31, (size_t)MCTX + (size_t)(seq - 32) * 2048, tid, wave, lane); }
    else { const int t2 = task - 256, seq = t2 >> 5; lru_task<8>(LA, LB, PROJ, O, slru, out, lds, l, false, seq, t2 & 31, (size_t)seq * 256, tid, wave, lane); }
}
__device__ __forceinline__ void m3_ssm_y(const bf16_t* PROJ, const bf16_t* KMl, const bf16_t* CMl, const bf16_t* HS, bf16_t* YS, int unit, int wave, int lane) {
    const int g = unit >> 3, bt0 = (unit & 7) * 12, fr = lane & 15, G4 = lane >> 4;
    const bf16_t* KMg = KMl + (size_t)g * 65536; const bf16_t* CMg = CMl + (size_t)g * 65536;
    bf16x8 kf[2][8], cf[2][8];
#pragma unroll
    for (int qi = 0; qi < 2; ++qi)
#pragma unroll
        for (int ks = 0; ks < 8; ++ks) { kf[qi][ks] = *(const bf16x8*)(KMg + (size_t)((2 * wave + qi) * 16 + fr) * 256 + ks * 32 + G4 * 8); cf[qi][ks] = *(const bf16x8*)(CMg + (size_t)((2 * wave + qi) * 16 + fr) * 256 + ks * 32 + G4 * 8); }
    for (int bt = bt0; bt < bt0 + 12; ++bt) {
        const int chunk = bt * 16 + fr;
        const bf16_t* up = PROJ + (size_t)(chunk * 16 + (G4 >> 1)) * NPROJ + C_SU + 16 * g + 8 * (G4 & 1);
        const bf16_t* hp = HS + ((size_t)chunk * 32 + g) * 256 + G4 * 8;
        f32x4 acc[2] = {(f32x4){0.f, 0.f, 0.f, 0.f}, (f32x4){0.f, 0.f, 0.f, 0.f}};
#pragma unroll
        for (int ks = 0; ks < 8; ++ks) { const bf16x8 bu = *(const bf16x8*)(up + (size_t)(2 * ks) * NPROJ), bh = *(const bf16x8*)(hp + ks * 32);
            acc[0] = mfma16(kf[0][ks], bu, acc[0]); acc[1] = mfma16(kf[1][ks], bu, acc[1]); acc[0] = mfma16(cf[0][ks], bh, acc[0]); acc[1] = mfma16(cf[1][ks], bh, acc[1]); }
#pragma unroll
        for (int qi = 0; qi < 2; ++qi) { const int t = 2 * wave + qi; u32x2 w; w.x = pk2(gelu_tanh(acc[qi][0]), gelu_tanh(acc[qi][1])); w.y = pk2(gelu_tanh(acc[qi][2]), gelu_tanh(acc[qi][3]));
            *(u32x2*)(YS + (size_t)(chunk * 16 + t) * 512 + g * 16 + 4 * G4) = w; }
    }
}
__device__ __forceinline__ void m3_ret_out(const bf16_t* PROJ, const bf16_t* SIN, bf16_t* O, const float* decl, const float* gnl, LAS unsigned char* lds, int unit, int tid, int wave, int lane) {
    const int cn = unit >> 2, hh = unit & 3, fr = lane & 15, G4 = lane >> 4;
    LAS unsigned char* Ks = lds; LAS unsigned char* Vs = lds + 128 * 272;
    const size_t row0 = (size_t)cn * 128;
    const float lgf = ret_log2gamma(decl[hh]), lgb = ret_log2gamma(decl[4 + hh]), scale = 0.08838834764831845f;
    __syncthreads();
    stage_rows<128>(Ks, 272, PROJ + row0 * NPROJ + C_RK + hh * 128, NPROJ, tid);
    stage_rows<128>(Vs, 288, PROJ + row0 * NPROJ + C_RV + hh * 128, NPROJ, tid);
    const int i = wave * 16 + fr;
    bf16x8 qf[4];
    { const bf16_t* qp = PROJ + (row0 + i) * NPROJ + C_RQ + hh * 128 + G4 * 8;
#pragma unroll
      for (int ks = 0; ks < 4; ++ks) qf[ks] = *(const bf16x8*)(qp + ks * 32); }
    __syncthreads();
    bf16x8 pf[4];
    {   f32x4 sa[8];
#pragma unroll
        for (int jt = 0; jt < 8; ++jt) { sa[jt] = (f32x4){0.f, 0.f, 0.f, 0.f};
#pragma unroll
            for (int ks = 0; ks < 4; ++ks) sa[jt] = mfma16(*(const LAS bf16x8*)(Ks + (jt * 16 + fr) * 272 + (ks * 32 + G4 * 8) * 2), qf[ks], sa[jt]); }
#pragma unroll
        for (int jt = 0; jt < 8; ++jt)
#pragma unroll
            for (int r = 0; r < 4; ++r) { const int dlt = i - (16 * jt + 4 * G4 + r); float f = 0.f;
                if (dlt >= 0) f += __builtin_amdgcn_exp2f((float)dlt * lgf); if (dlt <= 0) f += __builtin_amdgcn_exp2f((float)(-dlt) * lgb); sa[jt][r] *= f * scale; }
#pragma unroll
        for (int s = 0; s < 4; ++s) pf[s] = pack8(sa[2 * s], sa[2 * s + 1]);
    }
    const float wfi = __builtin_amdgcn_exp2f((float)(i + 1) * lgf) * scale, wbi = __builtin_amdgcn_exp2f((float)(128 - i) * lgb) * scale;
    const bf16_t* Sf = SIN + (size_t)((cn * 4 + hh) * 2) * 16384 + (size_t)fr * 128 + G4 * 8; const bf16_t* Sb = Sf + 16384;
    f32x4 o[8]; float sum = 0.f;
#pragma unroll
    for (int mt = 0; mt < 8; ++mt) {
        f32x4 oi = (f32x4){0.f, 0.f, 0.f, 0.f}, of = oi, ob = oi;
#pragma unroll
        for (int s = 0; s < 4; ++s) { oi = mfma16(frag_tr(Vs, 288, 32 * s + 4 * G4, 32 * s + 16 + 4 * G4, 16 * mt, lane), pf[s], oi);
            of = mfma16(*(const bf16x8*)(Sf + (size_t)mt * 2048 + s * 32), qf[s], of); ob = mfma16(*(const bf16x8*)(Sb + (size_t)mt * 2048 + s * 32), qf[s], ob); }
        o[mt] = oi + of * wfi + ob * wbi; sum += (o[mt][0] + o[mt][1]) + (o[mt][2] + o[mt][3]);
    }
    sum += __shfl_xor(sum, 16); sum += __shfl_xor(sum, 32);
    const float mu = sum * (1.0f / 128.0f); float q = 0.f;
#pragma unroll
    for (int mt = 0; mt < 8; ++mt) { o[mt] = o[mt] - mu; q += (o[mt][0] * o[mt][0] + o[mt][1] * o[mt][1]) + (o[mt][2] * o[mt][2] + o[mt][3] * o[mt][3]); }
    q += __shfl_xor(q, 16); q += __shfl_xor(q, 32);
    const float rstd = rsqrtf(q * (1.0f / 128.0f) + EPS);
#pragma unroll
    for (int mt = 0; mt < 8; ++mt) { const int dv0 = 16 * mt + 4 * G4; const f32x4 gn4 = *(const f32x4*)(gnl + hh * 128 + dv0);
        const u32x2 gw = *(const u32x2*)(PROJ + (row0 + i) * NPROJ + C_RG + hh * 128 + dv0);
        const float g0 = siluf_(bflo(gw.x)), g1 = siluf_(bfhi(gw.x)), g2 = siluf_(bflo(gw.y)), g3 = siluf_(bfhi(gw.y));
        u32x2 w; w.x = pk2(o[mt][0] * rstd * gn4[0] * g0, o[mt][1] * rstd * gn4[1] * g1); w.y = pk2(o[mt][2] * rstd * gn4[2] * g2, o[mt][3] * rstd * gn4[3] * g3);
        *(u32x2*)(O + (row0 + i) * D + hh * 128 + dv0) = w; }
}
#ifndef REP_PRO
#define REP_PRO 1
#endif
#ifndef REP_NORM1
#define REP_NORM1 1
#endif
#ifndef REP_GIN
#define REP_GIN 1
#endif
#ifndef REP_M1
#define REP_M1 1
#endif
#ifndef REP_M2
#define REP_M2 1
#endif
#ifndef REP_M3
#define REP_M3 1
#endif
#ifndef REP_M4
#define REP_M4 1
#endif
#ifndef REP_GP
#define REP_GP 1
#endif
#ifndef REP_GG
#define REP_GG 1
#endif
#ifndef REP_GO
#define REP_GO 1
#endif
#ifndef REP_NORM2
#define REP_NORM2 1
#endif
#ifndef REP_FF1
#define REP_FF1 1
#endif
#ifndef REP_FF2
#define REP_FF2 1
#endif
#ifndef PH_PRO
#define PH_PRO 1
#endif
#ifndef PH_NORM1
#define PH_NORM1 1
#endif
#ifndef PH_GIN
#define PH_GIN 1
#endif
#ifndef PH_M1
#define PH_M1 1
#endif
#ifndef PH_M2
#define PH_M2 1
#endif
#ifndef PH_M3
#define PH_M3 1
#endif
#ifndef PH_M4
#define PH_M4 1
#endif
#ifndef PH_GP
#define PH_GP 1
#endif
#ifndef PH_GG
#define PH_GG 1
#endif
#ifndef PH_GO
#define PH_GO 1
#endif
#ifndef PH_NORM2
#define PH_NORM2 1
#endif
#ifndef PH_FFN
#define PH_FFN 1
#endif

struct Args { const float* in[N_IN]; float* out; unsigned char* ws; };
__global__ void __launch_bounds__(512, 2) fwd_kernel(Args a) {
    extern __shared__ __attribute__((aligned(16))) unsigned char lds_raw[];
    LAS unsigned char* lds = (LAS unsigned char*)lds_raw;
    int tid = threadIdx.x; const int bid = blockIdx.x, G = gridDim.x, NT = G * 512, NGW = G * 8;
    int lane, wave, gtid, gw;
#define REIDX() do { tid = threadIdx.x; asm volatile("" : "+v"(tid)); lane = tid & 63; wave = __builtin_amdgcn_readfirstlane(tid >> 6); gtid = bid * 512 + tid; gw = bid * 8 + wave; } while (0)
    REIDX();
    unsigned char* ws = (unsigned char*)in_tab()[N_IN + 1]; float* out = (float*)in_tab()[N_IN];
    if (tid < 4) ((LAS unsigned*)(lds + LDS_MISC))[tid] = 0u;
    __syncthreads();
    XcdBarrier bar = xcd_barrier_post((unsigned*)(ws + WS_CTL) + CW_BAR, (volatile LAS unsigned*)(lds + LDS_MISC));
#define GRID_BAR() do { XcdBarrier b2_ = bar; asm volatile("" : "+s"(b2_.x)); xcd_barrier(b2_); } while (0)
    float* MOD = (float*)(ws + WS_MOD);
    bf16_t* H = (bf16_t*)(ws + WS_H); bf16_t* PROJ = (bf16_t*)(ws + WS_PROJ); bf16_t* OB = (bf16_t*)(ws + WS_O); bf16_t* PB = (bf16_t*)(ws + WS_P); bf16_t* MG = (bf16_t*)(ws + WS_MG);
    bf16_t* XC = (bf16_t*)(ws + WS_XC); bf16_t* LA = (bf16_t*)(ws + WS_LA); bf16_t* LB = (bf16_t*)(ws + WS_LB); float* HF = (float*)(ws + WS_HF); bf16_t* YS = (bf16_t*)(ws + WS_YS);
    float* BU = (float*)(ws + WS_BU); bf16_t* HS = (bf16_t*)(ws + WS_HS); float* KV = (float*)(ws + WS_KV); bf16_t* SIN = (bf16_t*)(ws + WS_SIN);
    float* X = out;

#if PH_PRO
    for (int rep = 0; rep < REP_PRO; ++rep) {
    REIDX();
    prologue_weights(in_tab(), ws, lds, gw, NGW, wave, lane);
    prologue_lru_w(in_tab(), ws, gtid, NT);
    __syncthreads();
    prologue_mod(in_tab(), ws, lds, bid, G, tid, wave, lane);
    prologue_ssm(in_tab(), ws, lds, (bid + 128) % G, G, tid);
    }
#endif
    GRID_BAR();

    for (int l = 0; l < DEPTH; ++l) {
        const float* modl = MOD + (size_t)l * 9 * 12288;
#if PH_NORM1
        for (int rep = 0; rep < REP_NORM1; ++rep) {
        REIDX();
        norm_phase(INP(I_XP), INP(I_XS), X, l == 0, INP(I_NORM1) + l * D, modl, 0, 1, H, gw, NGW, lane);
        }
#endif
        GRID_BAR();
#if PH_GIN
        for (int rep = 0; rep < REP_GIN; ++rep) {
        REIDX();
        { pg8::Gemm g{H, (const bf16_t*)(ws + WS_WIN1) + (size_t)l * NPROJ * D, MTOK, NPROJ, D, D, D, 1 << 20, 0}; pg8::StaticOrder S; S.init(MTOK, NPROJ, G, bid);
          EpiStore E{PROJ, NPROJ, 0}; pg8::gemm_phase<EpiStore>(lds, g, S, E); }
        }
#endif
        GRID_BAR();
#if PH_M1
        REIDX();
        m1_attn_prep(PROJ, INP(I_QN) + l * 128, INP(I_KN) + l * 128, out, l, gtid, NT);
        for (int rep = 0; rep < REP_M1; ++rep) {
        REIDX();
        m1_lru_conv(PROJ, XC, INP(I_LCW) + l * 4 * 512, INP(I_LCB) + l * 512, gtid, NT);
        for (int u = bid; u < 256; u += G) m1_ssm_bu(PROJ, (const bf16_t*)(ws + WS_SSMB) + (size_t)l * 32 * 65536, BU, u, wave, lane);
        for (int u = bid; u < NCHUNK128 * 4; u += G) m1_ret_kv(PROJ, KV, INP(I_RDEC) + l * 8, lds, u, tid, wave, lane);
        }
#endif
        GRID_BAR();
#if PH_M2
        for (int rep = 0; rep < REP_M2; ++rep) {
        REIDX();
        { pg8::Gemm g{XC, (const bf16_t*)(ws + WS_WLRU) + (size_t)l * 2048 * 512, MTOK, 2048, 512, 512, 512, 1 << 20, 0}; pg8::StaticOrder S; S.init(MTOK, 2048, G, bid);
          EpiLru E{XC, LA, LB, INP(I_LBA) + l * 1024, INP(I_LBX) + l * 1024, INP(I_LLAM) + l * 1024}; pg8::gemm_phase<EpiLru>(lds, g, S, E); }
        for (int u = bid; u < 768; u += G) m2_attn_unit(PROJ, INP(I_CK), INP(I_CV), OB, INP(I_SINK) + l * 4, lds, u, l, tid, wave, lane);
        for (int it = bid; it < 320; it += G) m2_ssm_scan(BU, HS, (const float*)(ws + WS_A16) + (size_t)l * 2 * 32 * 64 * 2, INP(I_SSRE), INP(I_SSIM), out, l, it, tid);
        m2_ret_scan(KV, SIN, INP(I_SRET), INP(I_RDEC) + l * 8, out, l, gtid, NT);
        }
#endif
        GRID_BAR();
#if PH_M3
        for (int rep = 0; rep < REP_M3; ++rep) {
        REIDX();
        for (int t = bid; t < 1280; t += G) m3_lru_scan(LA, LB, PROJ, OB, INP(I_SLRU), out, lds, l, t, tid, wave, lane);
        for (int u = bid; u < 256; u += G) m3_ssm_y(PROJ, (const bf16_t*)(ws + WS_SSMK) + (size_t)l * 32 * 65536, (const bf16_t*)(ws + WS_SSMC) + (size_t)l * 32 * 65536, HS, YS, u, wave, lane);
        for (int u = bid; u < NCHUNK128 * 4; u += G) m3_ret_out(PROJ, SIN, OB, INP(I_RDEC) + l * 8, INP(I_RGN) + l * 512, lds, u, tid, wave, lane);
        }
#endif
        GRID_BAR();
#if PH_M4
        for (int rep = 0; rep < REP_M4; ++rep) {
        REIDX();
        { pg8::Gemm g{YS, (const bf16_t*)(ws + WS_WGLU) + (size_t)l * 512 * 512, MTOK, 512, 512, 512, 512, 1 << 20, 0}; pg8::StaticOrder S; S.init(MTOK, 512, G, bid);
          EpiGlu E{YS, OB, INP(I_SBGLU) + l * 512}; pg8::gemm_phase<EpiGlu>(lds, g, S, E); }
        }
#endif
        GRID_BAR();
#if PH_GP
        for (int rep = 0; rep < REP_GP; ++rep) {
        REIDX();
        { pg8::Gemm g{OB, (const bf16_t*)(ws + WS_WBR) + (size_t)l * 8192 * 512, MTOK, 8192, 512, D, 512, 8, 512}; pg8::StaticOrder S; S.init(MTOK, 8192, G, bid);
          EpiStore E{PB, 8192, 0}; pg8::gemm_phase<EpiStore>(lds, g, S, E); }
        }
#endif
        GRID_BAR();
#if PH_GG
        for (int rep = 0; rep < REP_GG; ++rep) {
        REIDX();
        { pg8::Gemm g{H, (const bf16_t*)(ws + WS_WGATE) + (size_t)l * 8192 * D, MTOK, 8192, D, D, D, 1 << 20, 0}; pg8::StaticOrder S; S.init(MTOK, 8192, G, bid);
          EpiGate E{PB, MG}; pg8::gemm_phase<EpiGate>(lds, g, S, E); }
        }
#endif
        GRID_BAR();
#if PH_GO
        for (int rep = 0; rep < REP_GO; ++rep) {
        REIDX();
        { pg8::Gemm g{MG, (const bf16_t*)(ws + WS_WOUT) + (size_t)l * D * D, MTOK, D, D, D, D, 1 << 20, 0}; pg8::StaticOrder S; S.init(MTOK, D, G, bid);
          EpiResid E{X, rep == REP_GO - 1 ? X : (float*)PB, modl + 2 * 2048}; pg8::gemm_phase<EpiResid>(lds, g, S, E); }
        }
#endif
        GRID_BAR();
#if PH_NORM2
        for (int rep = 0; rep < REP_NORM2; ++rep) {
        REIDX();
        norm_phase(nullptr, nullptr, X, false, INP(I_NORM2) + l * D, modl, 3, 4, H, gw, NGW, lane);
        }
#endif
        GRID_BAR();
#if PH_FFN
        for (int rep = 0; rep < REP_FF1; ++rep) {
        REIDX();
        { pg8::Gemm g{H, (const bf16_t*)(ws + WS_WFF1) + (size_t)l * DFF * D, MTOK, DFF, D, D, D, 1 << 20, 0}; pg8::StaticOrder S; S.init(MTOK, DFF, G, bid);
          EpiStore E{PB, DFF, 1}; pg8::gemm_phase<EpiStore>(lds, g, S, E); }
        }
        GRID_BAR();
        for (int rep = 0; rep < REP_FF2; ++rep) {
        REIDX();
        { pg8::Gemm g{PB, (const bf16_t*)(ws + WS_WFF2) + (size_t)l * D * DFF, MTOK, D, DFF, DFF, DFF, 1 << 20, 0}; pg8::StaticOrder S; S.init(MTOK, D, G, bid);
          EpiResid E{X, rep == REP_FF2 - 1 ? X : (float*)PROJ, modl + 5 * 2048}; pg8::gemm_phase<EpiResid>(lds, g, S, E); }
        }
        GRID_BAR();
#endif
    }
}

extern "C" void kernel_launch(void* const* d_in, const int* in_sizes, int n_in, void* d_out, int out_size, void* d_ws, size_t ws_size, hipStream_t stream) {
    static int grid = 0;
    if (grid == 0) {
        if (n_in != N_IN || (size_t)out_size != O_END || ws_size < WS_END) { fprintf(stderr, "kernel_launch: unexpected shapes (n_in %d, out %d, ws %zu; need ws >= %zu)\n", n_in, out_size, ws_size, (size_t)WS_END); grid = -1; return; }
        int dev = 0, cus = 0;
        if (hipGetDevice(&dev) != hipSuccess || hipDeviceGetAttribute(&cus, hipDeviceAttributeMultiprocessorCount, dev) != hipSuccess) { grid = -1; return; }
        if (hipFuncSetAttribute((const void*)fwd_kernel, hipFuncAttributeMaxDynamicSharedMemorySize, LDS_BYTES) != hipSuccess) { fprintf(stderr, "kernel_launch: hipFuncSetAttribute failed\n"); grid = -1; return; }
        int per_cu = 0;
        if (hipOccupancyMaxActiveBlocksPerMultiprocessor(&per_cu, (const void*)fwd_kernel, 512, LDS_BYTES) != hipSuccess || per_cu < 1) { fprintf(stderr, "kernel_launch: occupancy query says %d blocks per CU\n", per_cu); grid = -1; (void)hipGetLastError(); return; }
        grid = cus;
    }
    if (grid < 0) return;
    (void)hipMemsetAsync((char*)d_ws + WS_CTL, 0, CTL_ZERO_BYTES, stream);
    Args a{};
    for (int i = 0; i < N_IN; ++i) a.in[i] = (const float*)d_in[i];
    a.out = (float*)d_out; a.ws = (unsigned char*)d_ws;
    hipLaunchKernelGGL(fwd_kernel, dim3(grid), dim3(512), LDS_BYTES, stream, a);
}
```

Measured before the change: 15.21 ms.

## Keep residual stream in bf16 and drop zero blocks from LRU gate GEMM

The fp32 residual stream held in the output buffer is replaced by a bf16 workspace copy. The norm and residual epilogues now read and write bf16 with 8-wide packed accesses, and fp32 is written to the output only in the last layer's FFN epilogue. The block-diagonal RG-LRU gate weight is repacked so the GEMM runs with K=128 per block instead of a zero-padded K=512, and the A-operand offset uses shift/mask in place of a division. The softplus term of the LRU decay is precomputed once in the prologue, and probe-only repeat macros plus dry-run epilogue flags are added. Rounding the residual to bf16 between sublayers adds numerical error.

Measured after the change: 14.80 ms. 2.7% less time.

```diff
diff --git a/kernel.hip b/kernel.hip
--- a/kernel.hip
+++ b/kernel.hip
@@ -17,7 +17,7 @@
 __host__ __device__ __forceinline__ void stage_rc(int b, int& R, int& C) { const int st = b / 1024, sb = b % 1024, swz = sb ^ (((sb >> 9) & 1) << 5); R = (st >> 1) * 16 + swz / 64; C = (st & 1) * 32 + (swz % 64) / 2; }
 __host__ __device__ __forceinline__ int perm32(int rho) { const int n = rho >> 4, i = rho & 15; return 8 * (i >> 2) + 4 * n + (i & 3); }
 struct Unit { int pm, pn; };
-struct Gemm { const bf16_t* A; const bf16_t* Bt; int M, N, K, lda, ldb, a_grp, a_gstride; };
+struct Gemm { const bf16_t* A; const bf16_t* Bt; int M, N, K, lda, ldb, a_shift, a_mask, a_gstride; };
 struct StaticOrder {
     int nM, nN, nwg, G, c;
     __host__ __device__ void init(int M, int N, int G_, int c_) { nM = M / BM; nN = N / BM; nwg = nM * nN; G = G_; c = c_; }
@@ -33,7 +33,7 @@
 template <class Epi>
 __device__ __forceinline__ void gemm_phase(LAS unsigned char* lds, const Gemm g, const StaticOrder& S, const Epi& E) {
     int tid = threadIdx.x; asm volatile("" : "+v"(tid)); const int wid = __builtin_amdgcn_readfirstlane(tid >> 6), lane = tid & 63, wr = wid >> 2, wc = wid & 3, fr = lane & 15, fq = lane >> 4;
-    const int K = g.K, nt = K / BK;
+    int K_ = g.K; asm volatile("" : "+s"(K_)); const int K = K_, nt = K / BK;
     unsigned voffA[2], voffB[2];
 #pragma unroll
     for (int i = 0; i < 2; ++i) { int R, C; stage_rc(tid * 16 + i * 8192, R, C); const int Rb = Epi::PERM ? ((R & ~31) + perm32(R & 31)) : R;
@@ -54,7 +54,7 @@
 #define PG8_WAIT_L(n) asm volatile("s_waitcnt lgkmcnt(" #n ")" ::: "memory")
 #define PG8_BAR __builtin_amdgcn_s_barrier()
 #define PG8_SCHED __builtin_amdgcn_sched_barrier(0)
-#define PG8_UA(u) ((const char*)g.A + (size_t)(u).pm * 2 * hsA + (size_t)(((u).pn / g.a_grp) * g.a_gstride) * 2)
+#define PG8_UA(u) ((const char*)g.A + (size_t)(u).pm * 2 * hsA + (size_t)((((u).pn >> g.a_shift) & g.a_mask) * g.a_gstride) * 2)
 #define PG8_UB(u) ((const char*)g.Bt + (size_t)(u).pn * 2 * hsB)
     Unit cur, nxt; int ui = 0;
     if (!S.next(0, cur)) return;
@@ -202,6 +202,7 @@
 constexpr size_t WS_CTL = 0, CTL_ZERO_BYTES = 1 * MiB;
 constexpr size_t WS_MOD = 1 * MiB;
 constexpr size_t WS_A16 = 3 * MiB;
+constexpr size_t WS_SPV = WS_A16 + 512 * 1024;
 constexpr size_t WS_SSMK = 4 * MiB;
 constexpr size_t WS_SSMC = 20 * MiB;
 constexpr size_t WS_SSMB = 36 * MiB;
@@ -218,7 +219,8 @@
 constexpr size_t WS_O = 894 * MiB;
 constexpr size_t WS_P = 990 * MiB;
 constexpr size_t WS_MG = 1374 * MiB;
-constexpr size_t WS_END = 1470 * MiB;
+constexpr size_t WS_XB = 1470 * MiB;
+constexpr size_t WS_END = 1566 * MiB;
 constexpr size_t WS_XC = WS_P;
 constexpr size_t WS_LA = WS_XC + 24 * MiB;
 constexpr size_t WS_LB = WS_LA + 48 * MiB;
@@ -228,7 +230,7 @@
 constexpr size_t WS_HS = WS_BU + 48 * MiB;
 constexpr size_t WS_KV = WS_HS + 24 * MiB;
 constexpr size_t WS_SIN = WS_KV + 96 * MiB;
-static_assert(WS_SIN + 48 * MiB <= WS_END, "mixer temporaries fit");
+static_assert(WS_SIN + 48 * MiB <= WS_XB, "mixer temporaries fit");
 constexpr int CW_BAR = 4096;
 constexpr int LDS_BYTES = 147456, LDS_MISC = 143360;
 
@@ -260,7 +262,7 @@
 
 struct EpiStore {
     static constexpr bool PERM = true;
-    bf16_t* O; int ldc; int relu2;
+    bf16_t* O; int ldc; int relu2; int dry;
     __device__ __forceinline__ void operator()(const f32x4 (&acc)[2][2][4][2], const pg8::Unit& u, int wr, int wc, int fr, int fq) const {
         const int row0 = u.pm * 256 + wr * 64 + fr, col0 = u.pn * 256 + wc * 32 + 8 * fq;
 #pragma unroll
@@ -273,28 +275,32 @@
 #pragma unroll
                         for (int j = 0; j < 4; ++j) { const float a = fmaxf(v0[j], 0.f), b = fmaxf(v1[j], 0.f); v0[j] = a * a; v1[j] = b * b; } }
                     u32x4 w; w.x = pk2(v0[0], v0[1]); w.y = pk2(v0[2], v0[3]); w.z = pk2(v1[0], v1[1]); w.w = pk2(v1[2], v1[3]);
-                    *(u32x4*)(rowp + bj * 128) = w; } }
+                    if (dry) asm volatile("" :: "v"(w)); else *(u32x4*)(rowp + bj * 128) = w; } }
     }
 };
 struct EpiResid {
-    static constexpr bool PERM = false;
-    const float* X; float* Xo; const float* gmod;
+    static constexpr bool PERM = true;
+    const bf16_t* Xi; bf16_t* Xo; float* Xf; const float* gmod; int dry;
     __device__ __forceinline__ void operator()(const f32x4 (&acc)[2][2][4][2], const pg8::Unit& u, int wr, int wc, int fr, int fq) const {
-        const int row0 = u.pm * 256 + wr * 64 + fr, col0 = u.pn * 256 + wc * 32 + 4 * fq;
+        const int row0 = u.pm * 256 + wr * 64 + fr, col0 = u.pn * 256 + wc * 32 + 8 * fq;
         const float* gp = gmod + (size_t)mod_row(u.pm) * 12288 + col0;
         f32x4 gv[2][2];
 #pragma unroll
         for (int bj = 0; bj < 2; ++bj)
 #pragma unroll
-            for (int n = 0; n < 2; ++n) gv[bj][n] = *(const f32x4*)(gp + bj * 128 + n * 16);
+            for (int n = 0; n < 2; ++n) gv[bj][n] = *(const f32x4*)(gp + bj * 128 + n * 4);
 #pragma unroll
         for (int ai = 0; ai < 2; ++ai)
 #pragma unroll
             for (int m = 0; m < 4; ++m) { const size_t ro = (size_t)(row0 + ai * 128 + m * 16) * D + col0;
 #pragma unroll
-                for (int bj = 0; bj < 2; ++bj)
-#pragma unroll
-                    for (int n = 0; n < 2; ++n) { const size_t o = ro + bj * 128 + n * 16; *(f32x4*)(Xo + o) = *(const f32x4*)(X + o) + gv[bj][n] * acc[ai][bj][m][n]; } }
+                for (int bj = 0; bj < 2; ++bj) { const size_t o = ro + bj * 128;
+                    if (dry) { const f32x4 t_ = gv[bj][0] * acc[ai][bj][m][0] + gv[bj][1] * acc[ai][bj][m][1]; asm volatile("" :: "v"(t_)); continue; }
+                    const u32x4 xw = *(const u32x4*)(Xi + o);
+                    f32x4 v0 = (f32x4){bflo(xw.x), bfhi(xw.x), bflo(xw.y), bfhi(xw.y)} + gv[bj][0] * acc[ai][bj][m][0];
+                    f32x4 v1 = (f32x4){bflo(xw.z), bfhi(xw.z), bflo(xw.w), bfhi(xw.w)} + gv[bj][1] * acc[ai][bj][m][1];
+                    if (Xf) { *(f32x4*)(Xf + o) = v0; *(f32x4*)(Xf + o + 4) = v1; }
+                    else { u32x4 w; w.x = pk2(v0[0], v0[1]); w.y = pk2(v0[2], v0[3]); w.z = pk2(v1[0], v1[1]); w.w = pk2(v1[2], v1[3]); *(u32x4*)(Xo + o) = w; } } }
     }
 };
 struct EpiGate {
@@ -317,24 +323,22 @@
     static constexpr bool PERM = true;
     const bf16_t* XC; bf16_t* LA; bf16_t* LB; const float* ba; const float* bx; const float* lam;
     __device__ __forceinline__ void operator()(const f32x4 (&acc)[2][2][4][2], const pg8::Unit& u, int wr, int wc, int fr, int fq) const {
-        const int row0 = u.pm * 256 + wr * 64 + fr, d = u.pn >> 2, ch0 = (u.pn & 3) * 128 + wc * 32 + 8 * fq;
-        float bav[8], bxv[8], spv[8];
-#pragma unroll
-        for (int e = 0; e < 8; ++e) { bav[e] = ba[d * 512 + ch0 + e]; bxv[e] = bx[d * 512 + ch0 + e]; spv[e] = -8.0f * LOG2E * log1pf(__expf(-lam[d * 512 + ch0 + e])); }
-#pragma unroll
-        for (int ai = 0; ai < 2; ++ai)
-#pragma unroll
-            for (int m = 0; m < 4; ++m) { const size_t row = (size_t)(row0 + ai * 128 + m * 16);
-                const u32x4 xw = *(const u32x4*)(XC + row * 512 + ch0);
-                float xv[8] = {bflo(xw.x), bfhi(xw.x), bflo(xw.y), bfhi(xw.y), bflo(xw.z), bfhi(xw.z), bflo(xw.w), bfhi(xw.w)};
-                float la[8], lb[8];
-#pragma unroll
-                for (int e = 0; e < 8; ++e) { const float r = sigmoidf_(acc[ai][0][m][e >> 2][e & 3] + bav[e]), ig = sigmoidf_(acc[ai][1][m][e >> 2][e & 3] + bxv[e]);
-                    const float l2 = r * spv[e], a = __builtin_amdgcn_exp2f(l2); la[e] = l2; lb[e] = sqrtf(fmaxf(1.0f - a * a, 0.f)) * ig * xv[e]; }
-                u32x4 w; w.x = pk2(la[0], la[1]); w.y = pk2(la[2], la[3]); w.z = pk2(la[4], la[5]); w.w = pk2(la[6], la[7]);
-                *(u32x4*)(LA + row * 1024 + d * 512 + ch0) = w;
-                w.x = pk2(lb[0], lb[1]); w.y = pk2(lb[2], lb[3]); w.z = pk2(lb[4], lb[5]); w.w = pk2(lb[6], lb[7]);
-                *(u32x4*)(LB + row * 1024 + d * 512 + ch0) = w; }
+        const int row0 = u.pm * 256 + wr * 64 + fr, d = u.pn >> 2;
+#pragma unroll
+        for (int n = 0; n < 2; ++n) { const int ch0 = (u.pn & 3) * 128 + wc * 32 + 8 * fq + 4 * n;
+            const f32x4 bav = *(const f32x4*)(ba + d * 512 + ch0), bxv = *(const f32x4*)(bx + d * 512 + ch0), spv = *(const f32x4*)(lam + d * 512 + ch0);
+#pragma unroll
+            for (int ai = 0; ai < 2; ++ai)
+#pragma unroll
+                for (int m = 0; m < 4; ++m) { const size_t row = (size_t)(row0 + ai * 128 + m * 16);
+                    const u32x2 xw = *(const u32x2*)(XC + row * 512 + ch0);
+                    const f32x4 xv = (f32x4){bflo(xw.x), bfhi(xw.x), bflo(xw.y), bfhi(xw.y)};
+                    f32x4 la, lb;
+#pragma unroll
+                    for (int e = 0; e < 4; ++e) { const float r = sigmoidf_(acc[ai][0][m][n][e] + bav[e]), ig = sigmoidf_(acc[ai][1][m][n][e] + bxv[e]);
+                        const float l2 = r * spv[e], a = __builtin_amdgcn_exp2f(l2); la[e] = l2; lb[e] = sqrtf(fmaxf(1.0f - a * a, 0.f)) * ig * xv[e]; }
+                    u32x2 w; w.x = pk2(la[0], la[1]); w.y = pk2(la[2], la[3]); *(u32x2*)(LA + row * 1024 + d * 512 + ch0) = w;
+                    w.x = pk2(lb[0], lb[1]); w.y = pk2(lb[2], lb[3]); *(u32x2*)(LB + row * 1024 + d * 512 + ch0) = w; } }
     }
 };
 struct EpiGlu {
@@ -393,14 +397,14 @@
 }
 __device__ __forceinline__ void prologue_lru_w(tab_t in, unsigned char* ws, int gtid, int NT) {
     bf16_t* WL = (bf16_t*)(ws + WS_WLRU);
-    for (int idx = gtid; idx < DEPTH * 2048 * 64; idx += NT) {
-        const int kc = idx & 63, rr = (idx >> 6) & 2047, l = idx >> 17;
+    for (int idx = gtid; idx < DEPTH * 2048 * 16; idx += NT) {
+        const int kc = idx & 15, rr = (idx >> 4) & 2047, l = idx >> 15;
         const int pn = rr >> 8, d = pn >> 2, nb = pn & 3, c = rr & 255, gate = c >> 7, cc = c & 127;
-        u32x4 o = (u32x4){0u, 0u, 0u, 0u};
-        if ((kc >> 4) == nb) { const float* src = (gate ? in[I_LWX] : in[I_LWA]) + ((size_t)((l * 2 + d) * 4 + nb) * 128 + (kc & 15) * 8) * 128 + cc;
-            o.x = pk2(src[0], src[128]); o.y = pk2(src[256], src[384]); o.z = pk2(src[512], src[640]); o.w = pk2(src[768], src[896]); }
-        *(u32x4*)(WL + ((size_t)l * 2048 + rr) * 512 + kc * 8) = o;
-    }
+        const float* src = (gate ? in[I_LWX] : in[I_LWA]) + ((size_t)((l * 2 + d) * 4 + nb) * 128 + kc * 8) * 128 + cc;
+        u32x4 o; o.x = pk2(src[0], src[128]); o.y = pk2(src[256], src[384]); o.z = pk2(src[512], src[640]); o.w = pk2(src[768], src[896]);
+        *(u32x4*)(WL + ((size_t)l * 2048 + rr) * 128 + kc * 8) = o;
+    }
+    for (int idx = gtid; idx < DEPTH * 1024; idx += NT) ((float*)(ws + WS_SPV))[idx] = -8.0f * LOG2E * log1pf(__expf(-in[I_LLAM][idx]));
 }
 __device__ __forceinline__ void prologue_mod(tab_t in, unsigned char* ws, LAS unsigned char* lds, int bid, int G, int tid, int wave, int lane) {
     LAS float* sc = (LAS float*)lds;
@@ -487,23 +491,35 @@
     }
     __syncthreads();
 }
-__device__ __forceinline__ void norm_phase(const float* xp, const float* xs, float* X, bool first, const float* gain, const float* modl, int sh_idx, int sc_idx, bf16_t* H, int gw, int NGW, int lane) {
+__device__ __forceinline__ void norm_phase(const float* xp, const float* xs, bf16_t* XB, bool first, const float* gain, const float* modl, int sh_idx, int sc_idx, bf16_t* H, int gw, int NGW, int lane) {
     for (int row = gw; row < MTOK; row += NGW) {
-        const float* src = first ? (row < MCTX ? xp + (size_t)row * D : xs + (size_t)(row - MCTX) * D) : X + (size_t)row * D;
         f32x4 v[8]; float ss = 0.f;
-#pragma unroll
-        for (int j = 0; j < 8; ++j) { v[j] = *(const f32x4*)(src + 4 * (lane + 64 * j)); ss += (v[j][0] * v[j][0] + v[j][1] * v[j][1]) + (v[j][2] * v[j][2] + v[j][3] * v[j][3]); }
+        if (first) { const float* src = row < MCTX ? xp + (size_t)row * D : xs + (size_t)(row - MCTX) * D;
+#pragma unroll
+            for (int j = 0; j < 4; ++j) { v[2 * j] = *(const f32x4*)(src + 8 * (lane + 64 * j)); v[2 * j + 1] = *(const f32x4*)(src + 8 * (lane + 64 * j) + 4); }
+#pragma unroll
+            for (int j = 0; j < 4; ++j) { u32x4 w; w.x = pk2(v[2 * j][0], v[2 * j][1]); w.y = pk2(v[2 * j][2], v[2 * j][3]); w.z = pk2(v[2 * j + 1][0], v[2 * j + 1][1]); w.w = pk2(v[2 * j + 1][2], v[2 * j + 1][3]);
+                *(u32x4*)(XB + (size_t)row * D + 8 * (lane + 64 * j)) = w;
+                v[2 * j] = (f32x4){bflo(w.x), bfhi(w.x), bflo(w.y), bfhi(w.y)}; v[2 * j + 1] = (f32x4){bflo(w.z), bfhi(w.z), bflo(w.w), bfhi(w.w)}; } }
+        else {
+#pragma unroll
+            for (int j = 0; j < 4; ++j) { const u32x4 w = *(const u32x4*)(XB + (size_t)row * D + 8 * (lane + 64 * j));
+                v[2 * j] = (f32x4){bflo(w.x), bfhi(w.x), bflo(w.y), bfhi(w.y)}; v[2 * j + 1] = (f32x4){bflo(w.z), bfhi(w.z), bflo(w.w), bfhi(w.w)}; } }
+#pragma unroll
+        for (int j = 0; j < 8; ++j) ss += (v[j][0] * v[j][0] + v[j][1] * v[j][1]) + (v[j][2] * v[j][2] + v[j][3] * v[j][3]);
 #pragma unroll
         for (int o = 1; o < 64; o <<= 1) ss += __shfl_xor(ss, o);
         const float rstd = rsqrtf(ss * (1.0f / D) + EPS);
         const int r = row < MCTX ? 0 : 1 + ((row - MCTX) >> 11);
         const float* mp = modl + (size_t)r * 12288;
 #pragma unroll
-        for (int j = 0; j < 8; ++j) { const int col = 4 * (lane + 64 * j);
-            const f32x4 g4 = *(const f32x4*)(gain + col), sc4 = *(const f32x4*)(mp + sc_idx * 2048 + col), sh4 = *(const f32x4*)(mp + sh_idx * 2048 + col);
-            const f32x4 y = v[j] * rstd * g4 * (sc4 + 1.0f) + sh4;
-            u32x2 w; w.x = pk2(y[0], y[1]); w.y = pk2(y[2], y[3]); *(u32x2*)(H + (size_t)row * D + col) = w;
-            if (first) *(f32x4*)(X + (size_t)row * D + col) = v[j]; }
+        for (int j = 0; j < 4; ++j) { const int col = 8 * (lane + 64 * j); u32x4 w;
+#pragma unroll
+            for (int h2 = 0; h2 < 2; ++h2) { const int c4 = col + 4 * h2;
+                const f32x4 g4 = *(const f32x4*)(gain + c4), sc4 = *(const f32x4*)(mp + sc_idx * 2048 + c4), sh4 = *(const f32x4*)(mp + sh_idx * 2048 + c4);
+                const f32x4 y = v[2 * j + h2] * rstd * g4 * (sc4 + 1.0f) + sh4;
+                if (h2 == 0) { w.x = pk2(y[0], y[1]); w.y = pk2(y[2], y[3]); } else { w.z = pk2(y[0], y[1]); w.w = pk2(y[2], y[3]); } }
+            *(u32x4*)(H + (size_t)row * D + col) = w; }
     }
 }
 
@@ -831,6 +847,39 @@
         u32x2 w; w.x = pk2(o[mt][0] * rstd * gn4[0] * g0, o[mt][1] * rstd * gn4[1] * g1); w.y = pk2(o[mt][2] * rstd * gn4[2] * g2, o[mt][3] * rstd * gn4[3] * g3);
         *(u32x2*)(O + (row0 + i) * D + hh * 128 + dv0) = w; }
 }
+#ifndef REP_M1A
+#define REP_M1A 1
+#endif
+#ifndef REP_M1B
+#define REP_M1B 1
+#endif
+#ifndef REP_M1C
+#define REP_M1C 1
+#endif
+#ifndef REP_M2A
+#define REP_M2A 1
+#endif
+#ifndef REP_M2B
+#define REP_M2B 1
+#endif
+#ifndef REP_M2C
+#define REP_M2C 1
+#endif
+#ifndef REP_M2D
+#define REP_M2D 1
+#endif
+#ifndef REP_M3A
+#define REP_M3A 1
+#endif
+#ifndef REP_M3B
+#define REP_M3B 1
+#endif
+#ifndef REP_M3C
+#define REP_M3C 1
+#endif
+#ifndef DRY_PROBE
+#define DRY_PROBE 0
+#endif
 #ifndef REP_PRO
 #define REP_PRO 1
 #endif
@@ -924,7 +973,7 @@
     bf16_t* H = (bf16_t*)(ws + WS_H); bf16_t* PROJ = (bf16_t*)(ws + WS_PROJ); bf16_t* OB = (bf16_t*)(ws + WS_O); bf16_t* PB = (bf16_t*)(ws + WS_P); bf16_t* MG = (bf16_t*)(ws + WS_MG);
     bf16_t* XC = (bf16_t*)(ws + WS_XC); bf16_t* LA = (bf16_t*)(ws + WS_LA); bf16_t* LB = (bf16_t*)(ws + WS_LB); float* HF = (float*)(ws + WS_HF); bf16_t* YS = (bf16_t*)(ws + WS_YS);
     float* BU = (float*)(ws + WS_BU); bf16_t* HS = (bf16_t*)(ws + WS_HS); float* KV = (float*)(ws + WS_KV); bf16_t* SIN = (bf16_t*)(ws + WS_SIN);
-    float* X = out;
+    bf16_t* XB = (bf16_t*)(ws + WS_XB);
 
 #if PH_PRO
     for (int rep = 0; rep < REP_PRO; ++rep) {
@@ -943,15 +992,15 @@
 #if PH_NORM1
         for (int rep = 0; rep < REP_NORM1; ++rep) {
         REIDX();
-        norm_phase(INP(I_XP), INP(I_XS), X, l == 0, INP(I_NORM1) + l * D, modl, 0, 1, H, gw, NGW, lane);
+        norm_phase(INP(I_XP), INP(I_XS), XB, l == 0, INP(I_NORM1) + l * D, modl, 0, 1, H, gw, NGW, lane);
         }
 #endif
         GRID_BAR();
 #if PH_GIN
         for (int rep = 0; rep < REP_GIN; ++rep) {
         REIDX();
-        { pg8::Gemm g{H, (const bf16_t*)(ws + WS_WIN1) + (size_t)l * NPROJ * D, MTOK, NPROJ, D, D, D, 1 << 20, 0}; pg8::StaticOrder S; S.init(MTOK, NPROJ, G, bid);
-          EpiStore E{PROJ, NPROJ, 0}; pg8::gemm_phase<EpiStore>(lds, g, S, E); }
+        { pg8::Gemm g{H, (const bf16_t*)(ws + WS_WIN1) + (size_t)l * NPROJ * D, MTOK, NPROJ, D, D, D, 0, 0, 0}; pg8::StaticOrder S; S.init(MTOK, NPROJ, G, bid);
+          EpiStore E{PROJ, NPROJ, 0, (DRY_PROBE && rep < REP_GIN - 1) ? 1 : 0}; pg8::gemm_phase<EpiStore>(lds, g, S, E); }
         }
 #endif
         GRID_BAR();
@@ -960,36 +1009,36 @@
         m1_attn_prep(PROJ, INP(I_QN) + l * 128, INP(I_KN) + l * 128, out, l, gtid, NT);
         for (int rep = 0; rep < REP_M1; ++rep) {
         REIDX();
-        m1_lru_conv(PROJ, XC, INP(I_LCW) + l * 4 * 512, INP(I_LCB) + l * 512, gtid, NT);
-        for (int u = bid; u < 256; u += G) m1_ssm_bu(PROJ, (const bf16_t*)(ws + WS_SSMB) + (size_t)l * 32 * 65536, BU, u, wave, lane);
-        for (int u = bid; u < NCHUNK128 * 4; u += G) m1_ret_kv(PROJ, KV, INP(I_RDEC) + l * 8, lds, u, tid, wave, lane);
+        for (int r_ = 0; r_ < REP_M1A; ++r_) { m1_lru_conv(PROJ, XC, INP(I_LCW) + l * 4 * 512, INP(I_LCB) + l * 512, gtid, NT); }
+        for (int r_ = 0; r_ < REP_M1B; ++r_) { for (int u = bid; u < 256; u += G) m1_ssm_bu(PROJ, (const bf16_t*)(ws + WS_SSMB) + (size_t)l * 32 * 65536, BU, u, wave, lane); }
+        for (int r_ = 0; r_ < REP_M1C; ++r_) { for (int u = bid; u < NCHUNK128 * 4; u += G) m1_ret_kv(PROJ, KV, INP(I_RDEC) + l * 8, lds, u, tid, wave, lane); }
         }
 #endif
         GRID_BAR();
 #if PH_M2
         for (int rep = 0; rep < REP_M2; ++rep) {
         REIDX();
-        { pg8::Gemm g{XC, (const bf16_t*)(ws + WS_WLRU) + (size_t)l * 2048 * 512, MTOK, 2048, 512, 512, 512, 1 << 20, 0}; pg8::StaticOrder S; S.init(MTOK, 2048, G, bid);
-          EpiLru E{XC, LA, LB, INP(I_LBA) + l * 1024, INP(I_LBX) + l * 1024, INP(I_LLAM) + l * 1024}; pg8::gemm_phase<EpiLru>(lds, g, S, E); }
-        for (int u = bid; u < 768; u += G) m2_attn_unit(PROJ, INP(I_CK), INP(I_CV), OB, INP(I_SINK) + l * 4, lds, u, l, tid, wave, lane);
-        for (int it = bid; it < 320; it += G) m2_ssm_scan(BU, HS, (const float*)(ws + WS_A16) + (size_t)l * 2 * 32 * 64 * 2, INP(I_SSRE), INP(I_SSIM), out, l, it, tid);
-        m2_ret_scan(KV, SIN, INP(I_SRET), INP(I_RDEC) + l * 8, out, l, gtid, NT);
+        for (int r_ = 0; r_ < REP_M2A; ++r_) { pg8::Gemm g{XC, (const bf16_t*)(ws + WS_WLRU) + (size_t)l * 2048 * 128, MTOK, 2048, 128, 512, 128, 0, 3, 128}; pg8::StaticOrder S; S.init(MTOK, 2048, G, bid);
+          EpiLru E{XC, LA, LB, INP(I_LBA) + l * 1024, INP(I_LBX) + l * 1024, (const float*)(ws + WS_SPV) + l * 1024}; pg8::gemm_phase<EpiLru>(lds, g, S, E); }
+        for (int r_ = 0; r_ < REP_M2B; ++r_) { for (int u = bid; u < 768; u += G) m2_attn_unit(PROJ, INP(I_CK), INP(I_CV), OB, INP(I_SINK) + l * 4, lds, u, l, tid, wave, lane); }
+        for (int r_ = 0; r_ < REP_M2C; ++r_) { for (int it = bid; it < 320; it += G) m2_ssm_scan(BU, HS, (const float*)(ws + WS_A16) + (size_t)l * 2 * 32 * 64 * 2, INP(I_SSRE), INP(I_SSIM), out, l, it, tid); }
+        for (int r_ = 0; r_ < REP_M2D; ++r_) { m2_ret_scan(KV, SIN, INP(I_SRET), INP(I_RDEC) + l * 8, out, l, gtid, NT); }
         }
 #endif
         GRID_BAR();
 #if PH_M3
         for (int rep = 0; rep < REP_M3; ++rep) {
         REIDX();
-        for (int t = bid; t < 1280; t += G) m3_lru_scan(LA, LB, PROJ, OB, INP(I_SLRU), out, lds, l, t, tid, wave, lane);
-        for (int u = bid; u < 256; u += G) m3_ssm_y(PROJ, (const bf16_t*)(ws + WS_SSMK) + (size_t)l * 32 * 65536, (const bf16_t*)(ws + WS_SSMC) + (size_t)l * 32 * 65536, HS, YS, u, wave, lane);
-        for (int u = bid; u < NCHUNK128 * 4; u += G) m3_ret_out(PROJ, SIN, OB, INP(I_RDEC) + l * 8, INP(I_RGN) + l * 512, lds, u, tid, wave, lane);
+        for (int r_ = 0; r_ < REP_M3A; ++r_) { for (int t = bid; t < 1280; t += G) m3_lru_scan(LA, LB, PROJ, OB, INP(I_SLRU), out, lds, l, t, tid, wave, lane); }
+        for (int r_ = 0; r_ < REP_M3B; ++r_) { for (int u = bid; u < 256; u += G) m3_ssm_y(PROJ, (const bf16_t*)(ws + WS_SSMK) + (size_t)l * 32 * 65536, (const bf16_t*)(ws + WS_SSMC) + (size_t)l * 32 * 65536, HS, YS, u, wave, lane); }
+        for (int r_ = 0; r_ < REP_M3C; ++r_) { for (int u = bid; u < NCHUNK128 * 4; u += G) m3_ret_out(PROJ, SIN, OB, INP(I_RDEC) + l * 8, INP(I_RGN) + l * 512, lds, u, tid, wave, lane); }
         }
 #endif
         GRID_BAR();
 #if PH_M4
         for (int rep = 0; rep < REP_M4; ++rep) {
         REIDX();
-        { pg8::Gemm g{YS, (const bf16_t*)(ws + WS_WGLU) + (size_t)l * 512 * 512, MTOK, 512, 512, 512, 512, 1 << 20, 0}; pg8::StaticOrder S; S.init(MTOK, 512, G, bid);
+        { pg8::Gemm g{YS, (const bf16_t*)(ws + WS_WGLU) + (size_t)l * 512 * 512, MTOK, 512, 512, 512, 512, 0, 0, 0}; pg8::StaticOrder S; S.init(MTOK, 512, G, bid);
           EpiGlu E{YS, OB, INP(I_SBGLU) + l * 512}; pg8::gemm_phase<EpiGlu>(lds, g, S, E); }
         }
 #endif
@@ -997,15 +1046,15 @@
 #if PH_GP
         for (int rep = 0; rep < REP_GP; ++rep) {
         REIDX();
-        { pg8::Gemm g{OB, (const bf16_t*)(ws + WS_WBR) + (size_t)l * 8192 * 512, MTOK, 8192, 512, D, 512, 8, 512}; pg8::StaticOrder S; S.init(MTOK, 8192, G, bid);
-          EpiStore E{PB, 8192, 0}; pg8::gemm_phase<EpiStore>(lds, g, S, E); }
+        { pg8::Gemm g{OB, (const bf16_t*)(ws + WS_WBR) + (size_t)l * 8192 * 512, MTOK, 8192, 512, D, 512, 3, 0xffff, 512}; pg8::StaticOrder S; S.init(MTOK, 8192, G, bid);
+          EpiStore E{PB, 8192, 0, 0}; pg8::gemm_phase<EpiStore>(lds, g, S, E); }
         }
 #endif
         GRID_BAR();
 #if PH_GG
         for (int rep = 0; rep < REP_GG; ++rep) {
         REIDX();
-        { pg8::Gemm g{H, (const bf16_t*)(ws + WS_WGATE) + (size_t)l * 8192 * D, MTOK, 8192, D, D, D, 1 << 20, 0}; pg8::StaticOrder S; S.init(MTOK, 8192, G, bid);
+        { pg8::Gemm g{H, (const bf16_t*)(ws + WS_WGATE) + (size_t)l * 8192 * D, MTOK, 8192, D, D, D, 0, 0, 0}; pg8::StaticOrder S; S.init(MTOK, 8192, G, bid);
           EpiGate E{PB, MG}; pg8::gemm_phase<EpiGate>(lds, g, S, E); }
         }
 #endif
@@ -1013,29 +1062,29 @@
 #if PH_GO
         for (int rep = 0; rep < REP_GO; ++rep) {
         REIDX();
-        { pg8::Gemm g{MG, (const bf16_t*)(ws + WS_WOUT) + (size_t)l * D * D, MTOK, D, D, D, D, 1 << 20, 0}; pg8::StaticOrder S; S.init(MTOK, D, G, bid);
-          EpiResid E{X, rep == REP_GO - 1 ? X : (float*)PB, modl + 2 * 2048}; pg8::gemm_phase<EpiResid>(lds, g, S, E); }
+        { pg8::Gemm g{MG, (const bf16_t*)(ws + WS_WOUT) + (size_t)l * D * D, MTOK, D, D, D, D, 0, 0, 0}; pg8::StaticOrder S; S.init(MTOK, D, G, bid);
+          EpiResid E{XB, XB, nullptr, modl + 2 * 2048, rep < REP_GO - 1 ? 1 : 0}; pg8::gemm_phase<EpiResid>(lds, g, S, E); }
         }
 #endif
         GRID_BAR();
 #if PH_NORM2
         for (int rep = 0; rep < REP_NORM2; ++rep) {
         REIDX();
-        norm_phase(nullptr, nullptr, X, false, INP(I_NORM2) + l * D, modl, 3, 4, H, gw, NGW, lane);
+        norm_phase(nullptr, nullptr, XB, false, INP(I_NORM2) + l * D, modl, 3, 4, H, gw, NGW, lane);
         }
 #endif
         GRID_BAR();
 #if PH_FFN
         for (int rep = 0; rep < REP_FF1; ++rep) {
         REIDX();
-        { pg8::Gemm g{H, (const bf16_t*)(ws + WS_WFF1) + (size_t)l * DFF * D, MTOK, DFF, D, D, D, 1 << 20, 0}; pg8::StaticOrder S; S.init(MTOK, DFF, G, bid);
-          EpiStore E{PB, DFF, 1}; pg8::gemm_phase<EpiStore>(lds, g, S, E); }
+        { pg8::Gemm g{H, (const bf16_t*)(ws + WS_WFF1) + (size_t)l * DFF * D, MTOK, DFF, D, D, D, 0, 0, 0}; pg8::StaticOrder S; S.init(MTOK, DFF, G, bid);
+          EpiStore E{PB, DFF, 1, 0}; pg8::gemm_phase<EpiStore>(lds, g, S, E); }
         }
         GRID_BAR();
         for (int rep = 0; rep < REP_FF2; ++rep) {
         REIDX();
-        { pg8::Gemm g{PB, (const bf16_t*)(ws + WS_WFF2) + (size_t)l * D * DFF, MTOK, D, DFF, DFF, DFF, 1 << 20, 0}; pg8::StaticOrder S; S.init(MTOK, D, G, bid);
-          EpiResid E{X, rep == REP_FF2 - 1 ? X : (float*)PROJ, modl + 5 * 2048}; pg8::gemm_phase<EpiResid>(lds, g, S, E); }
+        { pg8::Gemm g{PB, (const bf16_t*)(ws + WS_WFF2) + (size_t)l * D * DFF, MTOK, D, DFF, DFF, DFF, 0, 0, 0}; pg8::StaticOrder S; S.init(MTOK, D, G, bid);
+          EpiResid E{XB, XB, l == DEPTH - 1 ? out : nullptr, modl + 5 * 2048, rep < REP_FF2 - 1 ? 1 : 0}; pg8::gemm_phase<EpiResid>(lds, g, S, E); }
         }
         GRID_BAR();
 #endif
```
